# Performance work log

Measured on AMD Instinct MI355X. Metric: run time of the kernel, lower is better.

## Reference

```python
"""Hybrid diffusion / flow-matching backbone over latent tokens.

DEPTH layers, each: adaLN-modulated RMSNorm -> ONE combined input projection whose
columns are split among three parallel head groups (differential attention with 2-D
axial rotary | bidirectional HGRN2 gated linear recurrence | FNet 2-D Fourier mixing)
-> concatenation over head groups -> ONE output projection -> gated residual; then
adaLN-modulated RMSNorm -> gated ConvFFN -> gated residual. Context tokens form an
un-noised prefix processed by the same weights (modulated by c_ctx) and read only
context; latent tokens read context + latent.

Inputs:  x (BATCH, SEQ, D_MODEL), c (BATCH, D_MODEL), ctx (BATCH, CTX_LEN, D_MODEL),
         c_ctx (D_MODEL,), per-layer weights stacked over a leading DEPTH axis.
Output:  latent stream (BATCH, SEQ, D_MODEL) after the final RMSNorm.
"""
import math
import jax, jax.numpy as jnp
from jax import lax
import numpy as np

D_MODEL = 1024
BATCH = 8
SEQ = 2048
DEPTH = 2

GRID_W = 64
CTX_LEN = 256
N_HEADS_A = 4
DH_A = 64
DV_A = 2 * DH_A
WIDTH_A = N_HEADS_A * DV_A
N_HEADS_B = 4
DK_B = 64
DV_B = 64
WIDTH_BK = N_HEADS_B * DK_B
WIDTH_B = N_HEADS_B * DV_B
FN_GROUPS = 4
FN_GROUP_DIM = 64
WIDTH_C = FN_GROUPS * FN_GROUP_DIM
MIX_WIDTH = WIDTH_A + WIDTH_B + WIDTH_C
PROJ_SIZES = (WIDTH_A, WIDTH_A, WIDTH_A, WIDTH_BK, WIDTH_BK, WIDTH_BK, WIDTH_B, WIDTH_B, WIDTH_C)
PROJ_WIDTH = 3 * WIDTH_A + 3 * WIDTH_BK + 2 * WIDTH_B + WIDTH_C
D_FF = 2816
CONV_W = 3
Q_BLOCK = 128
CHUNK = 64
ROPE_BASE = 10000.0
EPS = 1e-6


def rms_norm(x, w):
    xf = x.astype(jnp.float32)
    y = xf * lax.rsqrt(jnp.mean(xf * xf, axis=-1, keepdims=True) + EPS)
    return (y * w.astype(jnp.float32)).astype(x.dtype)


def modulate(h, shift, scale):
    return h * (1 + scale) + shift


def flip(a):
    return jnp.flip(a, axis=1)


def axial_rope(rows):
    pos_r = jnp.repeat(jnp.arange(rows), GRID_W).astype(jnp.float32)
    pos_c = jnp.tile(jnp.arange(GRID_W), rows).astype(jnp.float32)
    half = DH_A // 2
    inv_freq = ROPE_BASE ** (-jnp.arange(0, half, 2, dtype=jnp.float32) / half)
    ang_r = pos_r[:, None] * inv_freq
    ang_c = pos_c[:, None] * inv_freq
    ang = jnp.concatenate([ang_r, ang_r, ang_c, ang_c], axis=-1)
    return jnp.cos(ang), jnp.sin(ang)


def _rotate_half(p):
    h = p.shape[-1] // 2
    return jnp.concatenate([-p[..., h:], p[..., :h]], axis=-1)


def apply_axial_rope(t, cos, sin):
    t_row, t_col = jnp.split(t, 2, axis=-1)
    rot = jnp.concatenate([_rotate_half(t_row), _rotate_half(t_col)], axis=-1)
    cos = cos[None, :, None, None, :]
    sin = sin[None, :, None, None, :]
    return (t * cos + rot * sin).astype(t.dtype)


def diff_attend(q, k, v, lam):
    s = jnp.einsum('bqhcd,bkhcd->bhcqk', q, k).astype(jnp.float32) * (DH_A ** -0.5)
    p = jax.nn.softmax(s, axis=-1)
    a = p[:, :, 0] - lam * p[:, :, 1]
    return jnp.einsum('bhqk,bkhd->bqhd', a, v.astype(jnp.float32))


def diff_attend_blocks(q, k, v, lam):
    b, l = q.shape[:2]
    nb = l // Q_BLOCK
    qb = q.reshape(b, nb, Q_BLOCK, N_HEADS_A, 2, DH_A).transpose(1, 0, 2, 3, 4, 5)
    o = lax.map(lambda blk: diff_attend(blk, k, v, lam), qb)
    return o.transpose(1, 0, 2, 3, 4).reshape(b, l, N_HEADS_A, DV_A)


def diff_head_norm(o, w, lam_init):
    b, l = o.shape[:2]
    return (rms_norm(o, w) * (1.0 - lam_init)).reshape(b, l, WIDTH_A)


def log_forget(z, lb):
    zf = z.astype(jnp.float32)
    return jnp.logaddexp(jnp.log(lb), jnp.log1p(-lb) + jax.nn.log_sigmoid(zf))


def hgrn_scan(q, k, v, logf, s0):
    b, l, h, _ = q.shape
    dv = v.shape[-1]
    nc = l // CHUNK

    def chunks(a):
        return a.reshape(b, nc, CHUNK, h, a.shape[-1]).transpose(1, 0, 3, 2, 4)

    lower = jnp.tril(jnp.ones((CHUNK, CHUNK), dtype=bool))[:, :, None]

    def step(state, blk):
        qc, kc, vc, gc = blk
        cum = jnp.cumsum(gc, axis=2)
        rel = jnp.where(lower, cum[:, :, :, None, :] - cum[:, :, None, :, :], -jnp.inf)
        scores = jnp.einsum('bhtd,bhsd,bhtsd->bhts', qc, kc, jnp.exp(rel))
        o = (jnp.einsum('bhts,bhsv->bhtv', scores, vc)
             + jnp.einsum('bhtd,bhdv->bhtv', qc * jnp.exp(cum), state))
        cum_end = cum[:, :, -1:, :]
        state = (jnp.exp(cum_end)[:, :, 0, :, None] * state
                 + jnp.einsum('bhsd,bhsv->bhdv', kc * jnp.exp(cum_end - cum), vc))
        return state, o

    state, o = lax.scan(step, s0, (chunks(q), chunks(k), chunks(v), chunks(logf)))
    return o.transpose(1, 0, 3, 2, 4).reshape(b, l, h, dv), state


def hgrn_final_state(k, v, logf):
    tail = flip(jnp.cumsum(flip(logf), axis=1)) - logf
    return jnp.einsum('blhk,blhv->bhkv', k * jnp.exp(tail), v)


def hgrn_bidir(m, s_fwd, s_bwd):
    o_f, st_f = hgrn_scan(m['qh'], m['kf'], m['vh'], m['gf'], s_fwd)
    o_b, st_b = hgrn_scan(flip(m['qh']), flip(m['kb']), flip(m['vh']), flip(m['gb']), s_bwd)
    return o_f + flip(o_b), st_f, st_b


def hgrn_out(o, og, w):
    b, l = o.shape[:2]
    return (rms_norm(o, w) * jax.nn.silu(og.astype(jnp.float32))).reshape(b, l, WIDTH_B)


def fourier_mix(u, w):
    b, l, _ = u.shape
    ug = u.astype(jnp.float32).reshape(b, l, FN_GROUPS, FN_GROUP_DIM)
    y = jnp.fft.fft2(ug, axes=(1, 3), norm='ortho').real.reshape(b, l, WIDTH_C)
    return y.astype(u.dtype) @ w


def conv_ffn(h, w_up, conv_w, conv_b, w_down):
    u = h @ w_up
    up = jnp.pad(u, ((0, 0), (1, 1), (0, 0)))
    u = up[:, :-2] * conv_w[0] + up[:, 1:-1] * conv_w[1] + up[:, 2:] * conv_w[2] + conv_b
    gate, val = jnp.split(u, 2, axis=-1)
    return (jax.nn.silu(gate) * val) @ w_down


def unpack(p, lb):
    b, l, _ = p.shape
    idx = np.cumsum(PROJ_SIZES)[:-1].tolist()
    qa, ka, va, qh, zf, zb, ih, gh, uf = jnp.split(p, idx, axis=-1)
    gf = log_forget(zf, lb[0]).reshape(b, l, N_HEADS_B, DK_B)
    gb = log_forget(zb, lb[1]).reshape(b, l, N_HEADS_B, DK_B)
    return {
        'qa': qa.reshape(b, l, N_HEADS_A, 2, DH_A),
        'ka': ka.reshape(b, l, N_HEADS_A, 2, DH_A),
        'va': va.reshape(b, l, N_HEADS_A, DV_A),
        'qh': qh.reshape(b, l, N_HEADS_B, DK_B).astype(jnp.float32),
        'gf': gf, 'gb': gb,
        'kf': -jnp.expm1(gf), 'kb': -jnp.expm1(gb),
        'vh': ih.reshape(b, l, N_HEADS_B, DV_B).astype(jnp.float32),
        'og': gh.reshape(b, l, N_HEADS_B, DV_B),
        'uf': uf,
    }


def merge(att, rec, four, w_out, dt):
    return jnp.concatenate([att.astype(dt), rec.astype(dt), four.astype(dt)], axis=-1) @ w_out


def setup_inputs(seed: int = 0) -> dict:
    key = jax.random.key(seed)
    ks = jax.random.split(key, 20)
    f32 = jnp.float32

    def nrm(k, shape, s):
        return s * jax.random.normal(k, shape, f32)

    return {
        'x': nrm(ks[0], (BATCH, SEQ, D_MODEL), 1.0),
        'c': nrm(ks[1], (BATCH, D_MODEL), 1.0),
        'ctx': nrm(ks[2], (BATCH, CTX_LEN, D_MODEL), 1.0),
        'c_ctx': nrm(ks[3], (D_MODEL,), 1.0),
        'w_ada': nrm(ks[4], (DEPTH, D_MODEL, 6 * D_MODEL), 0.5 * D_MODEL ** -0.5),
        'b_ada': nrm(ks[5], (DEPTH, 6 * D_MODEL), 0.02),
        'norm1_w': 1.0 + nrm(ks[6], (DEPTH, D_MODEL), 0.05),
        'norm2_w': 1.0 + nrm(ks[7], (DEPTH, D_MODEL), 0.05),
        'w_in': nrm(ks[8], (DEPTH, D_MODEL, PROJ_WIDTH), D_MODEL ** -0.5),
        'lam_qk': nrm(ks[9], (DEPTH, 4, DH_A), 0.1),
        'subln_w': 1.0 + nrm(ks[10], (DEPTH, DV_A), 0.05),
        'lb_param': nrm(ks[11], (DEPTH, 2, WIDTH_BK), 0.5),
        'hgrn_norm_w': 1.0 + nrm(ks[12], (DEPTH, DV_B), 0.05),
        'w_fnet': nrm(ks[13], (DEPTH, WIDTH_C, WIDTH_C), WIDTH_C ** -0.5),
        'w_out': nrm(ks[14], (DEPTH, MIX_WIDTH, D_MODEL), MIX_WIDTH ** -0.5),
        'w_up': nrm(ks[15], (DEPTH, D_MODEL, 2 * D_FF), D_MODEL ** -0.5),
        'conv_w': jnp.array([0.0, 1.0, 0.0], f32)[None, :, None] + nrm(ks[16], (DEPTH, CONV_W, 2 * D_FF), 0.2),
        'conv_b': nrm(ks[17], (DEPTH, 2 * D_FF), 0.02),
        'w_down': nrm(ks[18], (DEPTH, D_FF, D_MODEL), D_FF ** -0.5),
        'final_norm_w': 1.0 + nrm(ks[19], (D_MODEL,), 0.05),
    }


def reference(x, c, ctx, c_ctx, w_ada, b_ada, norm1_w, norm2_w, w_in, lam_qk, subln_w,
              lb_param, hgrn_norm_w, w_fnet, w_out, w_up, conv_w, conv_b, w_down, final_norm_w):
    b, l, _ = x.shape
    rows = l // GRID_W
    cos, sin = axial_rope(rows)
    lb_all = jnp.cumsum(jax.nn.softmax(lb_param.astype(jnp.float32), axis=0), axis=0)
    lb_all = lb_all - lb_all[0:1]
    c_act = jax.nn.silu(c)
    cc_act = jax.nn.silu(c_ctx)
    xc = ctx
    for li in range(DEPTH):
        last = li == DEPTH - 1
        dt = x.dtype
        mod = c_act @ w_ada[li] + b_ada[li]
        sh1, sc1, g1, sh2, sc2, g2 = jnp.split(mod[:, None, :], 6, axis=-1)
        mod_c = cc_act @ w_ada[li] + b_ada[li]
        sh1c, sc1c, g1c, sh2c, sc2c, g2c = jnp.split(mod_c[None, None, :], 6, axis=-1)
        lam_init = 0.8 - 0.6 * math.exp(-0.3 * li)
        lq1, lk1, lq2, lk2 = lam_qk[li].astype(jnp.float32)
        lam = jnp.exp(jnp.sum(lq1 * lk1)) - jnp.exp(jnp.sum(lq2 * lk2)) + lam_init

        m = unpack(modulate(rms_norm(x, norm1_w[li]), sh1, sc1) @ w_in[li], lb_all[li])
        mc = unpack(modulate(rms_norm(xc, norm1_w[li]), sh1c, sc1c) @ w_in[li], lb_all[li])

        k_all = jnp.concatenate([mc['ka'], apply_axial_rope(m['ka'], cos, sin)], axis=1)
        v_all = jnp.concatenate([mc['va'], m['va']], axis=1)
        att = diff_head_norm(diff_attend_blocks(apply_axial_rope(m['qa'], cos, sin), k_all, v_all, lam),
                             subln_w[li], lam_init)

        if last:
            s_f = hgrn_final_state(mc['kf'], mc['vh'], mc['gf'])
            s_b = hgrn_final_state(flip(mc['kb']), flip(mc['vh']), flip(mc['gb']))
        else:
            zeros = jnp.zeros((xc.shape[0], N_HEADS_B, DK_B, DV_B), jnp.float32)
            o_c, s_f, s_b = hgrn_bidir(mc, zeros, zeros)
        o_l, _, _ = hgrn_bidir(m, s_f, s_b)
        rec = hgrn_out(o_l, m['og'], hgrn_norm_w[li])

        four = fourier_mix(m['uf'], w_fnet[li])

        x = x + g1 * merge(att, rec, four, w_out[li], dt)
        x = x + g2 * conv_ffn(modulate(rms_norm(x, norm2_w[li]), sh2, sc2),
                              w_up[li], conv_w[li], conv_b[li], w_down[li])

        if not last:
            att_c = diff_head_norm(diff_attend(mc['qa'], mc['ka'], mc['va'], lam), subln_w[li], lam_init)
            rec_c = hgrn_out(o_c, mc['og'], hgrn_norm_w[li])
            four_c = fourier_mix(mc['uf'], w_fnet[li])
            xc = xc + g1c * merge(att_c, rec_c, four_c, w_out[li], dt)
            xc = xc + g2c * conv_ffn(modulate(rms_norm(xc, norm2_w[li]), sh2c, sc2c),
                                     w_up[li], conv_w[li], conv_b[li], w_down[li])
    return rms_norm(x, final_norm_w)
```

## Files before the change

kernel.hip:

```cpp
#include <hip/hip_runtime.h>
#include <hip/hip_cooperative_groups.h>
#include <cstdio>
#include <cstdint>
__device__ __forceinline__ int tid_opaque() { int t = threadIdx.x; asm volatile("" : "+v"(t)); return t; }
namespace pg8 {
#define PG8_LAS __attribute__((address_space(3)))
typedef unsigned short bf16_t;
typedef short bf16x8 __attribute__((ext_vector_type(8)));
typedef float f32x4 __attribute__((ext_vector_type(4)));
typedef unsigned u32x4 __attribute__((ext_vector_type(4)));
constexpr int BM = 256, BK = 64, HALF = 128, HTB = HALF * BK * 2  , STAGE_BYTES = 8 * HTB, NXCD = 8, WGM = 8;

__host__ __device__ __forceinline__ int lds_byte(int r, int c) { const int st = (r >> 4) * 2 + (c >> 5), rr = r & 15, cc = c & 31, ob = rr * 64 + cc * 2; return st * 1024 + (ob ^ (((ob >> 9) & 1) << 5)); }
__host__ __device__ __forceinline__ void stage_rc(int b, int& R, int& C) { const int st = b / 1024, sb = b % 1024, swz = sb ^ (((sb >> 9) & 1) << 5); R = (st >> 1) * 16 + swz / 64; C = (st & 1) * 32 + (swz % 64) / 2; }
__host__ __device__ __forceinline__ int perm32(int rho) { const int n = rho >> 4, i = rho & 15; return 8 * (i >> 2) + 4 * n + (i & 3); }

struct Unit { int pm, pn; };
struct Gemm { const bf16_t* A; const bf16_t* Bt; int M, N, K, pad; };

struct StaticOrder {
    int nM, nN, nwg, G, c;
    __host__ __device__ void init(int M, int N, int G_, int c_) { nM = M / BM; nN = N / BM; nwg = nM * nN; G = G_; c = c_; }
    __host__ __device__ bool next(int i, Unit& u) const {
        const long L = (long)i * G + c; if (L >= nwg) return false;
        int wgid = (int)L; { const int q = nwg / NXCD, r = nwg % NXCD, xcd = wgid % NXCD, off = wgid / NXCD; wgid = (xcd < r ? xcd * (q + 1) : r * (q + 1) + (xcd - r) * q) + off; }
        const int nig = WGM * nN, gid = wgid / nig, fm = gid * WGM, gsz = (nM - fm) < WGM ? (nM - fm) : WGM;
        u.pm = fm + ((wgid % nig) % gsz); u.pn = (wgid % nig) / gsz; return true;
    }
    __device__ __forceinline__ long a_off(int pm, size_t tstep) const { return (long)pm * (long)tstep; }
    __device__ __forceinline__ void a_ready(const Unit&) const {}
    __device__ __forceinline__ void done(const Unit&) const {}
};

template <class Epi, class Sched, bool ALIGN_EPI = false, bool SP2 = false>
__device__ __forceinline__ void gemm_phase(PG8_LAS unsigned char* lds, const Gemm g, const Sched& S, const Epi& E) {
    const int tid = tid_opaque(), wid = __builtin_amdgcn_readfirstlane(tid >> 6), lane = tid & 63, wr = wid >> 2, wc = wid & 3, fr = lane & 15, fq = lane >> 4;
    const int K = g.K, nt = K / BK;
    unsigned voffA[2], voffB[2];
#pragma unroll
    for (int i = 0; i < 2; ++i) { int R, C; stage_rc(tid * 16 + i * 8192, R, C); const int Rb = Epi::PERM ? ((R & ~31) + perm32(R & 31)) : R;
        voffA[i] = (unsigned)(R * K + C) * 2u; voffB[i] = (unsigned)(Rb * K + C) * 2u; }
    const size_t kstep = (size_t)(BK * 2);
    const size_t hstep = (size_t)HALF * K * 2;
    const size_t tstep = 2 * hstep;
    const unsigned ldsw = (unsigned)wid * 1024u;
    const int aoff = lds_byte(wr * 64 + fr, fq * 8), boff = lds_byte(wc * 32 + fr, fq * 8);
#define PG8_SA(b, h) (((b) * 2 + (h)) * HTB)
#define PG8_SB(b, h) ((4 + (b) * 2 + (h)) * HTB)
#define PG8_STAGE(bufoff, gbase, voff) do { _Pragma("unroll") for (int _i = 0; _i < 2; ++_i) \
        __builtin_amdgcn_global_load_lds((const unsigned*)((const char*)(gbase) + (voff)[_i]), (PG8_LAS unsigned*)(lds + (bufoff) + ldsw + _i * 8192), 16, 0, 0); } while (0)
#define PG8_LDA(dst, b, h) do { _Pragma("unroll") for (int m = 0; m < 4; ++m) _Pragma("unroll") for (int k = 0; k < 2; ++k) dst[m][k] = *(const PG8_LAS bf16x8*)(lds + PG8_SA(b, h) + aoff + m * 2048 + k * 1024); } while (0)
#define PG8_LDB(dst, b, h) do { _Pragma("unroll") for (int n = 0; n < 2; ++n) _Pragma("unroll") for (int k = 0; k < 2; ++k) dst[n][k] = *(const PG8_LAS bf16x8*)(lds + PG8_SB(b, h) + boff + n * 2048 + k * 1024); } while (0)
#define PG8_MMA(ai, bj, At, Bt) do { __builtin_amdgcn_s_setprio(1); _Pragma("unroll") for (int m = 0; m < 4; ++m) _Pragma("unroll") for (int n = 0; n < 2; ++n) _Pragma("unroll") for (int k = 0; k < 2; ++k) \
        acc[ai][bj][m][n] = __builtin_amdgcn_mfma_f32_16x16x32_bf16(Bt[n][k], At[m][k], acc[ai][bj][m][n], 0, 0, 0); __builtin_amdgcn_s_setprio(0); } while (0)
#define PG8_WAIT_V(n) asm volatile("s_waitcnt vmcnt(" #n ")" ::: "memory")
#define PG8_WAIT_L(n) asm volatile("s_waitcnt lgkmcnt(" #n ")" ::: "memory")
#define PG8_BAR __builtin_amdgcn_s_barrier()
#define PG8_SCHED __builtin_amdgcn_sched_barrier(0)
    Unit cur, nxt; int ui = 0;
    if (!S.next(0, cur)) return;
    f32x4 acc[2][2][4][2];
#pragma unroll
    for (int a = 0; a < 2; ++a)
#pragma unroll
        for (int b = 0; b < 2; ++b)
#pragma unroll
            for (int m = 0; m < 4; ++m)
#pragma unroll
                for (int n = 0; n < 2; ++n) acc[a][b][m][n] = (f32x4){0.f, 0.f, 0.f, 0.f};
    bf16x8 At[4][2], B0[2][2], B1[2][2];
    const char* cA = (const char*)g.A + S.a_off(cur.pm, tstep); const char* cB = (const char*)g.Bt + (size_t)cur.pn * tstep;
    S.a_ready(cur);
    if constexpr (SP2) {
        PG8_STAGE(PG8_SB(0, 0), cB, voffB); PG8_STAGE(PG8_SB(0, 1), cB + hstep, voffB); PG8_STAGE(PG8_SA(0, 0), cA, voffA); PG8_STAGE(PG8_SA(0, 1), cA + hstep, voffA);
        if (wr == 1) PG8_BAR;
        PG8_WAIT_V(2); PG8_BAR;
        PG8_STAGE(PG8_SB(1, 0), cB + kstep, voffB); PG8_STAGE(PG8_SA(1, 0), cA + kstep, voffA); PG8_STAGE(PG8_SB(1, 1), cB + hstep + kstep, voffB);
        PG8_WAIT_V(6); PG8_BAR;
    } else {
        PG8_STAGE(PG8_SB(0, 0), cB, voffB); PG8_STAGE(PG8_SA(0, 0), cA, voffA); PG8_STAGE(PG8_SB(0, 1), cB + hstep, voffB); PG8_STAGE(PG8_SA(0, 1), cA + hstep, voffA);
        if (wr == 1) PG8_BAR;
        PG8_WAIT_V(4); PG8_BAR;
        PG8_STAGE(PG8_SB(1, 0), cB + kstep, voffB); PG8_STAGE(PG8_SA(1, 0), cA + kstep, voffA); PG8_STAGE(PG8_SB(1, 1), cB + hstep + kstep, voffB);
        PG8_WAIT_V(6); PG8_BAR;
    }
    for (;;) {
        const bool has_next = S.next(ui + 1, nxt);
        const char* nA = has_next ? (const char*)g.A + S.a_off(nxt.pm, tstep) : cA; const char* nB = has_next ? (const char*)g.Bt + (size_t)nxt.pn * tstep : cB;
        for (int t = 0; t < nt; t += 2) {
            const bool last = (t == nt - 2);
            const char* a1 = cA + (size_t)(t + 1) * kstep;
            const char* a2 = last ? nA : cA + (size_t)(t + 2) * kstep; const char* b2 = last ? nB : cB + (size_t)(t + 2) * kstep;
            const char* a3 = a2 + kstep; const char* b3 = b2 + kstep;
            if (last && has_next) S.a_ready(nxt);
            if constexpr (SP2) {
            PG8_LDB(B0, 0, 0); PG8_LDB(B1, 0, 1); PG8_SCHED; PG8_LDA(At, 0, 0); PG8_STAGE(PG8_SA(1, 1), a1 + hstep, voffA);
            PG8_WAIT_V(8); PG8_WAIT_L(0); PG8_BAR; PG8_MMA(0, 0, At, B0); PG8_MMA(0, 1, At, B1); PG8_BAR; PG8_SCHED;
            PG8_LDA(At, 0, 1); PG8_STAGE(PG8_SB(0, 0), b2, voffB); PG8_STAGE(PG8_SB(0, 1), b2 + hstep, voffB); PG8_STAGE(PG8_SA(0, 0), a2, voffA);
            PG8_WAIT_V(8); PG8_WAIT_L(0); PG8_BAR; PG8_MMA(1, 0, At, B0); PG8_MMA(1, 1, At, B1); PG8_BAR; PG8_SCHED;
            PG8_LDB(B0, 1, 0); PG8_LDB(B1, 1, 1); PG8_SCHED; PG8_LDA(At, 1, 0); PG8_STAGE(PG8_SA(0, 1), a2 + hstep, voffA);
            PG8_WAIT_V(8); PG8_WAIT_L(0); PG8_BAR; PG8_MMA(0, 0, At, B0); PG8_MMA(0, 1, At, B1); PG8_BAR; PG8_SCHED;
            PG8_LDA(At, 1, 1); PG8_STAGE(PG8_SB(1, 0), b3, voffB); PG8_STAGE(PG8_SB(1, 1), b3 + hstep, voffB); PG8_STAGE(PG8_SA(1, 0), a3, voffA);
            PG8_WAIT_V(8); PG8_WAIT_L(0); PG8_BAR; PG8_MMA(1, 0, At, B0); PG8_MMA(1, 1, At, B1); PG8_BAR; PG8_SCHED;
            } else {
            PG8_LDB(B0, 0, 0); PG8_SCHED; PG8_LDA(At, 0, 0); PG8_STAGE(PG8_SA(1, 1), a1 + hstep, voffA);
            PG8_WAIT_L(8); PG8_BAR; PG8_WAIT_L(0); PG8_MMA(0, 0, At, B0); PG8_BAR; PG8_SCHED;
            PG8_LDB(B1, 0, 1); PG8_STAGE(PG8_SB(0, 0), b2, voffB);
            PG8_BAR; PG8_WAIT_L(0); PG8_MMA(0, 1, At, B1); PG8_BAR;
            PG8_LDA(At, 0, 1); PG8_STAGE(PG8_SA(0, 0), a2, voffA);
            PG8_BAR; PG8_WAIT_L(0); PG8_MMA(1, 0, At, B0); PG8_BAR; PG8_SCHED;
            PG8_STAGE(PG8_SB(0, 1), b2 + hstep, voffB);
            PG8_WAIT_V(6); PG8_BAR; PG8_MMA(1, 1, At, B1); PG8_BAR;
            PG8_LDB(B0, 1, 0); PG8_SCHED; PG8_LDA(At, 1, 0); PG8_STAGE(PG8_SA(0, 1), a2 + hstep, voffA);
            PG8_WAIT_L(8); PG8_BAR; PG8_WAIT_L(0); PG8_MMA(0, 0, At, B0); PG8_BAR; PG8_SCHED;
            PG8_LDB(B1, 1, 1); PG8_STAGE(PG8_SB(1, 0), b3, voffB);
            PG8_BAR; PG8_WAIT_L(0); PG8_MMA(0, 1, At, B1); PG8_BAR;
            PG8_LDA(At, 1, 1); PG8_STAGE(PG8_SA(1, 0), a3, voffA);
            PG8_BAR; PG8_WAIT_L(0); PG8_MMA(1, 0, At, B0); PG8_BAR; PG8_SCHED;
            PG8_STAGE(PG8_SB(1, 1), b3 + hstep, voffB);
            PG8_WAIT_V(6); PG8_BAR; PG8_MMA(1, 1, At, B1); PG8_BAR;
            }
        }
        if constexpr (ALIGN_EPI) { if (wr == 0) PG8_BAR; }
        if constexpr (!Epi::AFTER_DRAIN) { E(acc, cur, wr, wc, fr, fq); S.done(cur); }
        if (!has_next) break;
#pragma unroll
        for (int a = 0; a < 2; ++a)
#pragma unroll
            for (int b = 0; b < 2; ++b)
#pragma unroll
                for (int m = 0; m < 4; ++m)
#pragma unroll
                    for (int n = 0; n < 2; ++n) acc[a][b][m][n] = (f32x4){0.f, 0.f, 0.f, 0.f};
        cur = nxt; cA = nA; cB = nB; ++ui;
        if constexpr (ALIGN_EPI) { if (wr == 1) PG8_BAR; }
    }
    PG8_WAIT_V(0);
    if constexpr (!ALIGN_EPI) { if (wr == 0) PG8_BAR; }
    PG8_BAR;
    if constexpr (Epi::AFTER_DRAIN) { E.fused(acc, cur, wr, wc, fr, fq, lds, wid, lane); S.done(cur); }
#undef PG8_SA
#undef PG8_SB
#undef PG8_STAGE
#undef PG8_LDA
#undef PG8_LDB
#undef PG8_MMA
#undef PG8_WAIT_V
#undef PG8_WAIT_L
#undef PG8_BAR
#undef PG8_SCHED
}
}

using pg8::bf16_t; using pg8::bf16x8; using pg8::f32x4;
typedef float f32x16 __attribute__((ext_vector_type(16)));
typedef short s16x4 __attribute__((ext_vector_type(4)));
typedef unsigned u32x4 __attribute__((ext_vector_type(4)));
typedef unsigned u32x2 __attribute__((ext_vector_type(2)));
#define LAS __attribute__((address_space(3)))

constexpr int DM = 1024, NB = 8, SEQ = 2048, CTX = 256, MLAT = NB * SEQ, MCTX = NB * CTX, MTOT = MLAT + MCTX;
constexpr int PW = 3072, DFF = 2816, KEYS = SEQ + CTX, NCH = 36  ;
constexpr float EPS = 1e-6f;
constexpr float QSCALE = 0.125f * 1.4426950408889634f;

constexpr size_t MiB = 1u << 20;
constexpr size_t WS_CTL = 0;
constexpr size_t WS_MOD = 64 * 1024;
constexpr size_t WS_LAM = 512 * 1024;
constexpr size_t WS_LB = WS_LAM + 256;
constexpr size_t WS_ROPE = WS_LB + 4096;
constexpr size_t WS_STATS = 1 * MiB;
constexpr size_t WS_WIN = 4 * MiB;
constexpr size_t WS_WOUT = 16 * MiB;
constexpr size_t WS_WUP = 21 * MiB;
constexpr size_t WS_WDOWN = 32 * MiB;
constexpr size_t WS_DFT = 38 * MiB;
constexpr size_t WS_DFTC = 46 * MiB;
constexpr size_t WS_CTXX = 47 * MiB;
constexpr size_t WS_H = 55 * MiB;
constexpr size_t WS_QA = 91 * MiB;
constexpr size_t WS_KC = 109 * MiB;
constexpr size_t WS_VT = 127 * MiB;
constexpr size_t WS_QH = 145 * MiB;
constexpr size_t WS_VH = 154 * MiB;
constexpr size_t WS_OG = 163 * MiB;
constexpr size_t WS_UU = 172 * MiB;
constexpr size_t WS_GF = 181 * MiB;
constexpr size_t WS_GB = 199 * MiB;
constexpr size_t WS_L = 217 * MiB;
constexpr size_t WS_DC = 235 * MiB;
constexpr size_t WS_BT = 236 * MiB;
constexpr size_t WS_BTC = 244 * MiB;
constexpr size_t WS_FOLD = 245 * MiB;
constexpr size_t WS_G = 91 * MiB;
constexpr size_t WS_UCH = 190 * MiB;
constexpr size_t WS_END = 248 * MiB;

__device__ __forceinline__ bf16_t f2bf(float f) { unsigned u = __float_as_uint(f); return (bf16_t)((u + 0x7fffu + ((u >> 16) & 1u)) >> 16); }
__device__ __forceinline__ float bf2f(bf16_t h) { return __uint_as_float(((unsigned)h) << 16); }
__device__ __forceinline__ unsigned pk2(float lo, float hi) { return (unsigned)f2bf(lo) | ((unsigned)f2bf(hi) << 16); }
__device__ __forceinline__ float silu_f(float v) { return v / (1.f + __expf(-v)); }
__device__ __forceinline__ float wave_sum(float v) {
#pragma unroll
    for (int o = 1; o < 64; o <<= 1) v += __shfl_xor(v, o);
    return v;
}

template <class F> __device__ __forceinline__ void epi_for_each(const f32x4 (&acc)[2][2][4][2], const pg8::Unit& u, int wr, int wc, int fr, int fq, F f) {
#pragma unroll
    for (int ai = 0; ai < 2; ++ai)
#pragma unroll
        for (int m = 0; m < 4; ++m) { const int row = u.pm * 256 + ai * 128 + wr * 64 + m * 16 + fr;
#pragma unroll
            for (int bj = 0; bj < 2; ++bj) { const int col = u.pn * 256 + bj * 128 + wc * 32 + fq * 8;
                float v[8];
#pragma unroll
                for (int e = 0; e < 4; ++e) { v[e] = acc[ai][bj][m][0][e]; v[4 + e] = acc[ai][bj][m][1][e]; }
                f(row, col, v); } }
}
__device__ __forceinline__ void store8_bf16(bf16_t* p, const float* v) { u32x4 w; w.x = pk2(v[0], v[1]); w.y = pk2(v[2], v[3]); w.z = pk2(v[4], v[5]); w.w = pk2(v[6], v[7]); *(u32x4*)p = w; }

struct EpiStoreBf16 {
    static constexpr bool PERM = true, AFTER_DRAIN = false;
    bf16_t* O; int ldc, pad;
    __device__ __forceinline__ void operator()(const f32x4 (&acc)[2][2][4][2], const pg8::Unit& u, int wr, int wc, int fr, int fq) const {
        epi_for_each(acc, u, wr, wc, fr, fq, [&](int row, int col, float* v) __attribute__((always_inline)) { store8_bf16(O + (size_t)row * ldc + col, v); });
    }
};
struct EpiDft {
    static constexpr bool PERM = true, AFTER_DRAIN = false;
    bf16_t* MIX; int rowbase, L;
    __device__ __forceinline__ void operator()(const f32x4 (&acc)[2][2][4][2], const pg8::Unit& u, int wr, int wc, int fr, int fq) const {
        epi_for_each(acc, u, wr, wc, fr, fq, [&](int row, int col, float* v) __attribute__((always_inline)) { const int b = col >> 8, ch = col & 255; store8_bf16(MIX + (size_t)(rowbase + b * L + row) * DM + 768 + ch, v); });
    }
};
struct EpiResid {
    static constexpr bool PERM = true, AFTER_DRAIN = false;
    const float* xin_lat; const float* xin_ctx; float* xout_lat; float* xout_ctx; const float* mod; int goff, pad;
    __device__ __forceinline__ void operator()(const f32x4 (&acc)[2][2][4][2], const pg8::Unit& u, int wr, int wc, int fr, int fq) const {
        const bool ctx = u.pm >= 64; const float* gv = mod + (size_t)(ctx ? 8 : (u.pm >> 3)) * 6144 + goff;
        const float* xi = ctx ? xin_ctx - (size_t)MLAT * DM : xin_lat; float* xo = ctx ? xout_ctx - (size_t)MLAT * DM : xout_lat;
        epi_for_each(acc, u, wr, wc, fr, fq, [&](int row, int col, float* v) __attribute__((always_inline)) {
            const size_t off = (size_t)row * DM + col; const f32x4 g0 = *(const f32x4*)(gv + col), g1 = *(const f32x4*)(gv + col + 4);
            const f32x4 x0 = *(const f32x4*)(xi + off), x1 = *(const f32x4*)(xi + off + 4); f32x4 o0, o1;
            for (int e = 0; e < 4; ++e) { o0[e] = x0[e] + g0[e] * v[e]; o1[e] = x1[e] + g1[e] * v[4 + e]; }
            *(f32x4*)(xo + off) = o0; *(f32x4*)(xo + off + 4) = o1; });
    }
};
__device__ __forceinline__ float log_forget(float z, float lb) {
    const float e = __expf(-fabsf(z)), r = __builtin_amdgcn_rcpf(1.f + e);
    if (lb <= 0.f) { const float l1p = e < 0.01f ? e * (1.f - e * (0.5f - e * 0.33333333f)) : __logf(1.f + e); return fminf(z, 0.f) - l1p; }
    const float k = (1.f - lb) * (z >= 0.f ? e * r : r);
    return k < 0.01f ? -k * (1.f + k * (0.5f + k * 0.33333333f)) : __logf(1.f - k);
}
struct EpiInProj {
    static constexpr bool PERM = true, AFTER_DRAIN = false;
    bf16_t *QA, *KC, *VT, *QH, *VH, *OG, *UU; float *GF, *GB; const float* rope; const float* lb;
    __device__ __forceinline__ void operator()(const f32x4 (&acc)[2][2][4][2], const pg8::Unit& u, int wr, int wc, int fr, int fq) const {
        const int pn = u.pn; const bool ctx = u.pm >= 64;
        if (pn < 4) {
            epi_for_each(acc, u, wr, wc, fr, fq, [&](int row, int col, float* v) __attribute__((always_inline)) {
                int b, t; if (ctx) { const int rc = row - MLAT; b = rc >> 8; t = rc & 255; } else { b = row >> 11; t = row & 2047; }
                if (!ctx) {
                    const int cl = col & 63, gi = cl >> 5, i0 = cl & 31, j0 = i0 & 15; const bool second = i0 >= 16;
                    const int pos = gi ? (t & 63) : (t >> 6);
                    const float* ct = rope + pos * 16 + j0; const f32x4 c0 = *(const f32x4*)ct, c1 = *(const f32x4*)(ct + 4), s0 = *(const f32x4*)(ct + 1024), s1 = *(const f32x4*)(ct + 1028);
#pragma unroll
                    for (int e = 0; e < 8; ++e) { const float pr = __shfl_xor(v[e], 32); const float cs = e < 4 ? c0[e & 3] : c1[e & 3], sn = e < 4 ? s0[e & 3] : s1[e & 3]; v[e] = second ? v[e] * cs + pr * sn : v[e] * cs - pr * sn; }
                }
                if (pn < 2) {
#pragma unroll
                    for (int e = 0; e < 8; ++e) v[e] *= QSCALE;
                    store8_bf16(QA + (size_t)row * 512 + col, v);
                } else store8_bf16(KC + (size_t)(b * KEYS + (ctx ? t : CTX + t)) * 512 + (col - 512), v);
                asm volatile("" ::: "memory"); });
        } else if (pn < 6) {
            epi_for_each(acc, u, wr, wc, fr, fq, [&](int row, int col, float* v) __attribute__((always_inline)) {
                int b, t; if (ctx) { const int rc = row - MLAT; b = rc >> 8; t = rc & 255; } else { b = row >> 11; t = row & 2047; }
                const int cc = col - 1024, hh = cc >> 7, dv = cc & 127, key = ctx ? t : CTX + t;
                bf16_t* p = VT + ((size_t)((b * 4 + hh) * 128 + dv)) * KEYS + key;
#pragma unroll
                for (int e = 0; e < 8; ++e) p[(size_t)e * KEYS] = f2bf(v[e]);
                asm volatile("" ::: "memory"); });
        } else if (pn == 7 || pn == 8) {
            const float* lbp0 = lb + (pn == 7 ? 0 : 256) - (pn == 7 ? 1792 : 2048); float* G0 = (pn == 7 ? GF : GB) - (pn == 7 ? 1792 : 2048);
            epi_for_each(acc, u, wr, wc, fr, fq, [&](int row, int col, float* v) __attribute__((always_inline)) {
                const float* lbp = lbp0 + col; float* G = G0 + (size_t)row * 256 + col;
                (void)lbp; f32x4 o0, o1;
#pragma unroll
                for (int e = 0; e < 4; ++e) { o0[e] = v[e]; o1[e] = v[4 + e]; }
                *(f32x4*)G = o0; *(f32x4*)(G + 4) = o1;
                asm volatile("" ::: "memory"); });
        } else {
            bf16_t* dst = pn == 6 ? QH : pn == 9 ? VH : pn == 10 ? OG : UU; const int c0 = pn * 256; const bool act = pn == 10;
            epi_for_each(acc, u, wr, wc, fr, fq, [&](int row, int col, float* v) __attribute__((always_inline)) {
                if (act) {
#pragma unroll
                    for (int e = 0; e < 8; ++e) v[e] = silu_f(v[e]);
                }
                store8_bf16(dst + (size_t)row * 256 + (col - c0), v);
                asm volatile("" ::: "memory"); });
        }
    }
};

constexpr int KS_STRIDE = 272, VS_STRIDE = 136;
struct AttnArgs { const bf16_t* QA; const bf16_t* KC; const bf16_t* VT; float* STATS; bf16_t* MIX; const float* lamp; const float* subw; int nlat, nunits; };
template <int PASS> __device__ __forceinline__ void attn_unit(unsigned char* lds, const AttnArgs& A, int unit) {
    const int tid = tid_opaque(), lane = tid & 63, wid = tid >> 6, r32 = lane & 31, hi = lane >> 5;
    int b, h, qrow0, nkeys;
    if (unit < A.nlat) { b = unit >> 5; h = (unit >> 3) & 3; qrow0 = b * SEQ + (unit & 7) * 256; nkeys = KEYS; }
    else { const int uc = unit - A.nlat; b = uc >> 2; h = uc & 3; qrow0 = MLAT + b * CTX; nkeys = CTX; }
    unsigned char* Ks = lds; unsigned char* Vs = lds + 64 * KS_STRIDE;
    const int qrow = qrow0 + wid * 32 + r32;
    bf16x8 qf[2][4];
    { const bf16_t* qp = A.QA + (size_t)qrow * 512 + h * 128 + hi * 8;
#pragma unroll
      for (int c = 0; c < 2; ++c)
#pragma unroll
          for (int s = 0; s < 4; ++s) qf[c][s] = *(const bf16x8*)(qp + c * 64 + s * 16); }
    const float lam = A.lamp[0];
    float m0 = -1e30f, m1 = -1e30f, l0 = 0.f, l1 = 0.f, nM0 = 0.f, nM1 = 0.f;
    f32x16 O[4];
    if (PASS == 2) { nM0 = -A.STATS[(size_t)qrow * 8 + h * 2]; nM1 = -A.STATS[(size_t)qrow * 8 + h * 2 + 1];
#pragma unroll
        for (int d = 0; d < 4; ++d)
#pragma unroll
            for (int r = 0; r < 16; ++r) O[d][r] = 0.f; }
    const bf16_t* kbase = A.KC + (size_t)b * KEYS * 512 + h * 128;
    const bf16_t* vbase = A.VT + (size_t)((b * 4 + h) * 128) * KEYS;
    for (int t0 = 0; t0 < nkeys; t0 += 64) {
        __syncthreads();
#pragma unroll
        for (int i = 0; i < 2; ++i) { const int idx = tid + 512 * i, row = idx >> 4, ch = idx & 15;
            *(u32x4*)(Ks + row * KS_STRIDE + ch * 16) = *(const u32x4*)(kbase + (size_t)(t0 + row) * 512 + ch * 8); }
        if (PASS == 2) {
#pragma unroll
            for (int i = 0; i < 2; ++i) { const int idx = tid + 512 * i, row = idx >> 3, ch = idx & 7;
                const u32x4 w = *(const u32x4*)(vbase + (size_t)row * KEYS + t0 + ch * 8);
                u32x2 a, c2; a.x = w.x; a.y = w.y; c2.x = w.z; c2.y = w.w;
                *(u32x2*)(Vs + row * VS_STRIDE + ch * 16) = a; *(u32x2*)(Vs + row * VS_STRIDE + ch * 16 + 8) = c2; }
        }
        __syncthreads();
#pragma unroll
        for (int kb = 0; kb < 2; ++kb) {
            f32x16 S0, S1;
#pragma unroll
            for (int r = 0; r < 16; ++r) { S0[r] = nM0; S1[r] = nM1; }
            const unsigned char* kp = Ks + (kb * 32 + r32) * KS_STRIDE + hi * 16;
#pragma unroll
            for (int s = 0; s < 4; ++s) {
                const bf16x8 k0 = *(const bf16x8*)(kp + s * 32), k1 = *(const bf16x8*)(kp + 128 + s * 32);
                S0 = __builtin_amdgcn_mfma_f32_32x32x16_bf16(k0, qf[0][s], S0, 0, 0, 0);
                S1 = __builtin_amdgcn_mfma_f32_32x32x16_bf16(k1, qf[1][s], S1, 0, 0, 0);
            }
            if (PASS == 1) {
                float x0 = S0[0], x1 = S1[0];
#pragma unroll
                for (int r = 1; r < 16; ++r) { x0 = fmaxf(x0, S0[r]); x1 = fmaxf(x1, S1[r]); }
                x0 = fmaxf(x0, __shfl_xor(x0, 32)); x1 = fmaxf(x1, __shfl_xor(x1, 32));
                const float n0 = fmaxf(m0, x0), n1 = fmaxf(m1, x1);
                float a0 = 0.f, a1 = 0.f;
#pragma unroll
                for (int r = 0; r < 16; ++r) { a0 += __builtin_amdgcn_exp2f(S0[r] - n0); a1 += __builtin_amdgcn_exp2f(S1[r] - n1); }
                l0 = l0 * __builtin_amdgcn_exp2f(m0 - n0) + a0; l1 = l1 * __builtin_amdgcn_exp2f(m1 - n1) + a1; m0 = n0; m1 = n1;
            } else {
                bf16x8 pa[2];
#pragma unroll
                for (int sp = 0; sp < 2; ++sp) { float a[8];
#pragma unroll
                    for (int j = 0; j < 8; ++j) a[j] = __builtin_amdgcn_exp2f(S0[8 * sp + j]) - lam * __builtin_amdgcn_exp2f(S1[8 * sp + j]);
                    u32x4 w; w.x = pk2(a[0], a[1]); w.y = pk2(a[2], a[3]); w.z = pk2(a[4], a[5]); w.w = pk2(a[6], a[7]);
                    pa[sp] = __builtin_bit_cast(bf16x8, w); }
#pragma unroll
                for (int d = 0; d < 4; ++d)
#pragma unroll
                    for (int sp = 0; sp < 2; ++sp) {
                        const unsigned char* vp = Vs + (d * 32 + r32) * VS_STRIDE + (kb * 32 + 16 * sp + 4 * hi) * 2;
                        const s16x4 lo = *(const s16x4*)vp, hh = *(const s16x4*)(vp + 16);
                        const bf16x8 vf = (bf16x8){lo[0], lo[1], lo[2], lo[3], hh[0], hh[1], hh[2], hh[3]};
                        O[d] = __builtin_amdgcn_mfma_f32_32x32x16_bf16(vf, pa[sp], O[d], 0, 0, 0);
                    }
            }
        }
    }
    if (PASS == 1) {
        l0 += __shfl_xor(l0, 32); l1 += __shfl_xor(l1, 32);
        if (hi == 0) { A.STATS[(size_t)qrow * 8 + h * 2] = m0 + __log2f(l0); A.STATS[(size_t)qrow * 8 + h * 2 + 1] = m1 + __log2f(l1); }
    } else {
        float ss = 0.f;
#pragma unroll
        for (int d = 0; d < 4; ++d)
#pragma unroll
            for (int r = 0; r < 16; ++r) ss += O[d][r] * O[d][r];
        ss += __shfl_xor(ss, 32);
        const float sc = rsqrtf(ss * (1.f / 128.f) + EPS) * A.lamp[2];
        bf16_t* op = A.MIX + (size_t)qrow * DM + h * 128;
#pragma unroll
        for (int d = 0; d < 4; ++d)
#pragma unroll
            for (int g = 0; g < 4; ++g) { const int dv = d * 32 + 8 * g + 4 * hi; const f32x4 w = *(const f32x4*)(A.subw + dv);
                u32x2 pk; pk.x = pk2(O[d][4 * g] * sc * w[0], O[d][4 * g + 1] * sc * w[1]); pk.y = pk2(O[d][4 * g + 2] * sc * w[2], O[d][4 * g + 3] * sc * w[3]);
                *(u32x2*)(op + dv) = pk; }
    }
}

struct P {
    const float *x, *c, *ctx, *c_ctx, *w_ada, *b_ada, *norm1_w, *norm2_w, *w_in, *lam_qk, *subln_w, *lb_param, *hgrn_norm_w, *w_fnet, *w_out, *w_up, *conv_w, *conv_b, *w_down, *final_norm_w;
    float* out; unsigned char* ws;
};
#define WSP(T, off) ((T*)(p.ws + (off)))

__device__ __forceinline__ void small_tables(const P& p) {
    const int tid = tid_opaque(); float* lam_out = WSP(float, WS_LAM); float* lb_out = WSP(float, WS_LB); float* rope = WSP(float, WS_ROPE);
    if (tid < 2) {
        const float* q = p.lam_qk + tid * 256; float s1 = 0.f, s2 = 0.f;
        for (int i = 0; i < 64; ++i) { s1 += q[i] * q[64 + i]; s2 += q[128 + i] * q[192 + i]; }
        const float lam_init = 0.8f - 0.6f * expf(-0.3f * (float)tid);
        lam_out[tid] = expf(s1) - expf(s2) + lam_init; lam_out[2 + tid] = 1.f - lam_init;
    }
    for (int i = tid; i < 512; i += 512) { const float p0 = p.lb_param[i], p1 = p.lb_param[512 + i]; lb_out[i] = 0.f; lb_out[512 + i] = 1.f / (1.f + expf(p0 - p1)); }
    for (int i = tid; i < 1024; i += 512) { const int pos = i >> 4, j = i & 15; const double f = pow(10000.0, -(double)j / 16.0), a = (double)pos * f; rope[i] = (float)cos(a); rope[1024 + i] = (float)sin(a); }
}
__device__ __forceinline__ void adaln_unit(const P& p, unsigned char* lds, int unit) {
    float (*cs)[1024] = (float (*)[1024])lds; float (*red)[9][64] = (float (*)[9][64])(lds + 9 * 1024 * 4);
    const int tid = tid_opaque(), li = unit / 96, nb = unit % 96, n = nb * 64 + (tid & 63), ks = tid >> 6; float* mod = WSP(float, WS_MOD);
    __syncthreads();
    for (int i = tid; i < 9 * 1024; i += 512) { const int r = i >> 10, k = i & 1023; const float v = r < 8 ? p.c[r * 1024 + k] : p.c_ctx[k]; cs[r][k] = silu_f(v); }
    __syncthreads();
    float acc[9];
#pragma unroll
    for (int r = 0; r < 9; ++r) acc[r] = 0.f;
    const float* W = p.w_ada + (size_t)li * 1024 * 6144 + n;
#pragma unroll 4
    for (int k = ks * 128; k < ks * 128 + 128; ++k) { const float w = W[(size_t)k * 6144];
#pragma unroll
        for (int r = 0; r < 9; ++r) acc[r] += cs[r][k] * w; }
#pragma unroll
    for (int r = 0; r < 9; ++r) red[ks][r][tid & 63] = acc[r];
    __syncthreads();
    for (int i = tid; i < 9 * 64; i += 512) { const int r = i >> 6, nn = i & 63; float s = p.b_ada[li * 6144 + nb * 64 + nn];
        for (int q = 0; q < 8; ++q) s += red[q][r][nn];
        mod[((size_t)li * 9 + r) * 6144 + nb * 64 + nn] = s; }
}
__device__ __forceinline__ void transpose_unit(const float* W, int N, bf16_t* WT, int KT, int nt64, int unit, int upperm, unsigned char* lds) {
    float (*t)[65] = (float (*)[65])lds;
    const int tid = tid_opaque(), k0 = (unit / nt64) * 32, n0 = (unit % nt64) * 64;
    __syncthreads();
    { const int tx = tid & 63, ty = tid >> 6; const int np = n0 + tx; int col = np;
      if (upperm) { const int tile = np >> 8, w = np & 255; col = w < 128 ? tile * 128 + w : DFF + tile * 128 + (w - 128); }
#pragma unroll
      for (int i = ty; i < 32; i += 8) t[i][tx] = W[(size_t)(k0 + i) * N + col]; }
    __syncthreads();
    { const int kx = tid & 31, ny = tid >> 5;
#pragma unroll
      for (int i = ny; i < 64; i += 16) WT[(size_t)(n0 + i) * KT + k0 + kx] = f2bf(t[kx][i]); }
}
__device__ __forceinline__ void fold_unit(const P& p, unsigned char* lds, int unit) {
    float (*wf)[256] = (float (*)[256])lds;
    const int tid = tid_opaque(), li = unit >> 7, it = (unit >> 4) & 7, nt = unit & 15, i0 = it * 32, n0 = nt * 64;
    __syncthreads();
    for (int i = tid; i < 32 * 256; i += 512) wf[i >> 8][i & 255] = p.w_fnet[((size_t)li * 256 + i0 + (i >> 8)) * 256 + (i & 255)];
    __syncthreads();
    const int ii = tid >> 4, n4 = (tid & 15) * 4; const float* wo = p.w_out + ((size_t)li * 1024 + 768) * 1024 + n0 + n4;
    f32x4 s = {0.f, 0.f, 0.f, 0.f};
    for (int j = 0; j < 256; ++j) { const f32x4 w = *(const f32x4*)(wo + (size_t)j * 1024); const float a = wf[ii][j]; s[0] += a * w[0]; s[1] += a * w[1]; s[2] += a * w[2]; s[3] += a * w[3]; }
    bf16_t* o = WSP(bf16_t, WS_WOUT) + (size_t)li * DM * DM + (size_t)(n0 + n4) * DM + 768 + i0 + ii;
#pragma unroll
    for (int e = 0; e < 4; ++e) o[(size_t)e * DM] = f2bf(s[e]);
}
__device__ __forceinline__ void dftgen_elem(bf16_t* A, int L, int idx) {
    const int lp = idx / L, kk = idx % L, h = L / 2; const int k = kk <= h ? kk : kk - h;
    const int ph = (int)(((long)k * lp) % L);
    float s, c; sincospif(2.0f * (float)ph / (float)L, &s, &c);
    const float sc = rsqrtf((float)L);
    A[idx] = f2bf(kk <= h ? c * sc : -s * sc);
}
constexpr int TU_WIN = (DM / 32) * (PW / 64), TU_WOUT = (768 / 32) * (DM / 64), TU_WUP = (DM / 32) * (2 * DFF / 64), TU_WDOWN = (DFF / 32) * (DM / 64);
__device__ __forceinline__ void ffn_weight_units(const P& p, unsigned char* lds, int li, int u) {
    if (u < TU_WUP) transpose_unit(p.w_up + (size_t)li * DM * 2 * DFF, 2 * DFF, WSP(bf16_t, WS_WUP), DM, 2 * DFF / 64, u, 1, lds);
    else transpose_unit(p.w_down + (size_t)li * DFF * DM, DM, WSP(bf16_t, WS_WDOWN), DFF, DM / 64, u - TU_WUP, 0, lds);
}
__device__ __forceinline__ void ph_prologue(const P& p, unsigned char* lds) {
    const int G = gridDim.x, bid = blockIdx.x;
    if (bid == G - 1) small_tables(p);
    for (int u = bid; u < 192; u += G) adaln_unit(p, lds, u);
    for (int u = bid; u < 256; u += G) fold_unit(p, lds, u);
    constexpr int NT = 2 * TU_WIN + 2 * TU_WOUT + TU_WUP + TU_WDOWN;
    for (int u = bid; u < NT; u += G) {
        int r = u;
        if (r < 2 * TU_WIN) { const int li = r / TU_WIN; transpose_unit(p.w_in + (size_t)li * DM * PW, PW, WSP(bf16_t, WS_WIN) + (size_t)li * PW * DM, DM, PW / 64, r % TU_WIN, 0, lds); continue; } r -= 2 * TU_WIN;
        if (r < 2 * TU_WOUT) { const int li = r / TU_WOUT; transpose_unit(p.w_out + (size_t)li * DM * DM, DM, WSP(bf16_t, WS_WOUT) + (size_t)li * DM * DM, DM, DM / 64, r % TU_WOUT, 0, lds); continue; } r -= 2 * TU_WOUT;
        ffn_weight_units(p, lds, 0, r);
    }
    for (int i = bid * 512 + tid_opaque(); i < SEQ * SEQ; i += G * 512) dftgen_elem(WSP(bf16_t, WS_DFT), SEQ, i);
    for (int i = bid * 512 + tid_opaque(); i < CTX * CTX; i += G * 512) dftgen_elem(WSP(bf16_t, WS_DFTC), CTX, i);
}

__device__ __forceinline__ void ph_normmod(const float* xlat, const float* xctx, const float* w, const float* mod, bf16_t* H, int shoff, int nrows) {
    const int lane = tid_opaque() & 63, wv = tid_opaque() >> 6;
    for (int row = blockIdx.x * 8 + wv; row < nrows; row += gridDim.x * 8) {
        const float* src = row < MLAT ? xlat + (size_t)row * DM : xctx + (size_t)(row - MLAT) * DM;
        const float* mv = mod + (size_t)(row < MLAT ? (row >> 11) : 8) * 6144 + shoff;
        f32x4 v[4]; float ss = 0.f;
#pragma unroll
        for (int j = 0; j < 4; ++j) { v[j] = *(const f32x4*)(src + (lane + 64 * j) * 4); ss += v[j][0] * v[j][0] + v[j][1] * v[j][1] + v[j][2] * v[j][2] + v[j][3] * v[j][3]; }
        const float rstd = rsqrtf(wave_sum(ss) * (1.f / DM) + EPS);
#pragma unroll
        for (int j = 0; j < 4; ++j) { const int c = (lane + 64 * j) * 4;
            const f32x4 wv4 = *(const f32x4*)(w + c), sh = *(const f32x4*)(mv + c), sc = *(const f32x4*)(mv + 1024 + c);
            float o[4];
#pragma unroll
            for (int e = 0; e < 4; ++e) o[e] = (v[j][e] * rstd * wv4[e]) * (1.f + sc[e]) + sh[e];
            u32x2 pk; pk.x = pk2(o[0], o[1]); pk.y = pk2(o[2], o[3]);
            *(u32x2*)(H + (size_t)row * DM + c) = pk; }
    }
}
__device__ __forceinline__ void ph_finalnorm(float* x, const float* w, int nrows) {
    const int lane = tid_opaque() & 63, wv = tid_opaque() >> 6;
    for (int row = blockIdx.x * 8 + wv; row < nrows; row += gridDim.x * 8) {
        float* src = x + (size_t)row * DM;
        f32x4 v[4]; float ss = 0.f;
#pragma unroll
        for (int j = 0; j < 4; ++j) { v[j] = *(const f32x4*)(src + (lane + 64 * j) * 4); ss += v[j][0] * v[j][0] + v[j][1] * v[j][1] + v[j][2] * v[j][2] + v[j][3] * v[j][3]; }
        const float rstd = rsqrtf(wave_sum(ss) * (1.f / DM) + EPS);
#pragma unroll
        for (int j = 0; j < 4; ++j) { const int c = (lane + 64 * j) * 4; const f32x4 wv4 = *(const f32x4*)(w + c);
            f32x4 o; for (int e = 0; e < 4; ++e) o[e] = v[j][e] * rstd * wv4[e];
            *(f32x4*)(src + c) = o; }
    }
}

template <class Epi> __device__ __forceinline__ void ph_gemm(unsigned char* lds, const pg8::Gemm& g, const Epi& E) {
    pg8::StaticOrder S; S.init(g.M, g.N, (int)gridDim.x, (int)blockIdx.x);
    pg8::gemm_phase<Epi, pg8::StaticOrder, true, true>((LAS unsigned char*)lds, g, S, E);
}

constexpr int LS = 72;
__device__ __forceinline__ int hg_row(int b, int dir, int cs, int i) {
    int q = cs * 64 + i;
    if (q < CTX) return MLAT + b * CTX + (dir ? CTX - 1 - q : q);
    q -= CTX; return b * SEQ + (dir ? SEQ - 1 - q : q);
}
__device__ __forceinline__ f32x4 mm_tile(const bf16_t* A, const bf16_t* Bt, int tm, int tn, int lane, f32x4 acc) {
    const int r = lane & 15, q = lane >> 4;
#pragma unroll
    for (int ks = 0; ks < 2; ++ks) {
        const bf16x8 a = *(const bf16x8*)(A + (tm * 16 + r) * LS + ks * 32 + q * 8), b = *(const bf16x8*)(Bt + (tn * 16 + r) * LS + ks * 32 + q * 8);
        acc = __builtin_amdgcn_mfma_f32_16x16x32_bf16(a, b, acc, 0, 0, 0);
    }
    return acc;
}
struct HgArgs { const bf16_t* QH; const bf16_t* VH; const bf16_t* OG; const float* GF; const float* GB; bf16_t* L; float* DC; bf16_t* MIX; const float* wn; const float* lb; };
__device__ __forceinline__ void ph_hgrn_h1(unsigned char* lds, const HgArgs& A, int nunits) {
    bf16_t* K2t = (bf16_t*)lds; bf16_t* Vt = K2t + 64 * LS; float (*part)[64] = (float (*)[64])(lds + 2 * 64 * LS * 2);
    const int tid = tid_opaque(), lane = tid & 63, wid = tid >> 6, d = tid & 63, p8 = tid >> 6;
    for (int unit = blockIdx.x; unit < nunits; unit += gridDim.x) {
        const int seq = unit / NCH, cs = unit % NCH, dir = seq & 1, bh = seq >> 1, b = bh >> 2, h = bh & 3;
        const float* G = dir ? A.GB : A.GF; const float lbv = A.lb[dir * 256 + h * 64 + d];
        float g[8], c[8]; int rows[8];
#pragma unroll
        for (int e = 0; e < 8; ++e) { rows[e] = hg_row(b, dir, cs, 8 * p8 + e); g[e] = log_forget(G[(size_t)rows[e] * 256 + h * 64 + d], lbv); }
        c[0] = g[0];
#pragma unroll
        for (int e = 1; e < 8; ++e) c[e] = c[e - 1] + g[e];
        __syncthreads();
        part[p8][d] = c[7];
        __syncthreads();
        float off = 0.f, tot = 0.f;
#pragma unroll
        for (int q = 0; q < 8; ++q) { const float x = part[q][d]; tot += x; if (q < p8) off += x; }
#pragma unroll
        for (int e = 0; e < 8; ++e) { const float cc = c[e] + off; const float k = -expm1f(g[e]); K2t[d * LS + 8 * p8 + e] = f2bf(k * __expf(tot - cc)); }
#pragma unroll
        for (int e = 0; e < 8; ++e) Vt[d * LS + 8 * p8 + e] = A.VH[(size_t)rows[e] * 256 + h * 64 + d];
        if (p8 == 0) A.DC[(size_t)unit * 64 + d] = __expf(tot);
        __syncthreads();
        const int tm = wid >> 1; bf16_t* Lp = A.L + (size_t)unit * 4096;
#pragma unroll
        for (int j = 0; j < 2; ++j) { const int tn = 2 * (wid & 1) + j; f32x4 acc = {0.f, 0.f, 0.f, 0.f};
            acc = mm_tile(Vt, K2t, tm, tn, lane, acc);
#pragma unroll
            for (int r = 0; r < 4; ++r) Lp[(tm * 16 + 4 * (lane >> 4) + r) * 64 + tn * 16 + (lane & 15)] = f2bf(acc[r]); }
    }
}
__device__ __forceinline__ void ph_hgrn_scan(bf16_t* L, const float* DC) {
    for (int idx = blockIdx.x * 512 + tid_opaque(); idx < 64 * 4096; idx += gridDim.x * 512) {
        const int seq = idx >> 12, e = idx & 4095, d = e & 63;
        float S = 0.f;
        for (int cs = 0; cs < NCH; ++cs) { const size_t o = ((size_t)seq * NCH + cs) * 4096 + e; const float lv = bf2f(L[o]); L[o] = f2bf(S); S = DC[((size_t)seq * NCH + cs) * 64 + d] * S + lv; }
    }
}
__device__ __forceinline__ void ph_hgrn_h3(unsigned char* lds, const HgArgs& A, int nlat, int nunits) {
    bf16_t* Q1 = (bf16_t*)lds; bf16_t* K1 = Q1 + 64 * LS; bf16_t* Q2 = K1 + 64 * LS; bf16_t* Vt = Q2 + 64 * LS; bf16_t* St = Vt + 64 * LS; bf16_t* Sm = St + 64 * LS;
    float (*part)[64] = (float (*)[64])(lds + 6 * 64 * LS * 2); float (*Ol)[65] = (float (*)[65])(lds + 6 * 64 * LS * 2 + 8 * 64 * 4);
    const int tid = tid_opaque(), lane = tid & 63, wid = tid >> 6, d = tid & 63, p8 = tid >> 6;
    for (int unit = blockIdx.x; unit < nunits; unit += gridDim.x) {
        int b, h, J; bool ctx;
        if (unit < nlat) { ctx = false; b = unit >> 7; h = (unit >> 5) & 3; J = unit & 31; } else { const int uc = unit - nlat; ctx = true; b = uc >> 4; h = (uc >> 2) & 3; J = uc & 3; }
        for (int dir = 0; dir < 2; ++dir) {
            const int cs = ctx ? (dir ? 3 - J : J) : (dir ? 4 + 31 - J : 4 + J);
            const int seq = (b * 4 + h) * 2 + dir; const float* G = dir ? A.GB : A.GF; const float lbv = A.lb[dir * 256 + h * 64 + d];
            float g[8], c[8]; int rows[8];
#pragma unroll
            for (int e = 0; e < 8; ++e) { rows[e] = hg_row(b, dir, cs, 8 * p8 + e); g[e] = log_forget(G[(size_t)rows[e] * 256 + h * 64 + d], lbv); }
            c[0] = g[0];
#pragma unroll
            for (int e = 1; e < 8; ++e) c[e] = c[e - 1] + g[e];
            __syncthreads();
            part[p8][d] = c[7];
            __syncthreads();
            float off = 0.f, R = 0.f;
#pragma unroll
            for (int q = 0; q < 8; ++q) { const float x = part[q][d]; if (q < 4) R += x; if (q < p8) off += x; }
            const bf16_t* Sp = A.L + ((size_t)seq * NCH + cs) * 4096;
#pragma unroll
            for (int e = 0; e < 8; ++e) { const int i = 8 * p8 + e; const float cc = c[e] + off, k = -expm1f(g[e]), q = bf2f(A.QH[(size_t)rows[e] * 256 + h * 64 + d]);
                Q1[i * LS + d] = f2bf(q * __expf(cc - R)); K1[i * LS + d] = f2bf(k * __expf(R - cc)); Q2[i * LS + d] = f2bf(q * __expf(cc));
                Vt[d * LS + i] = A.VH[(size_t)rows[e] * 256 + h * 64 + d];
                St[i * LS + d] = Sp[i * 64 + d]; }
            __syncthreads();
            const int tm = wid >> 1, q4 = lane >> 4, r16 = lane & 15;
#pragma unroll
            for (int j = 0; j < 2; ++j) { const int tn = 2 * (wid & 1) + j; f32x4 acc = {0.f, 0.f, 0.f, 0.f};
                acc = mm_tile(Q1, K1, tm, tn, lane, acc);
#pragma unroll
                for (int r = 0; r < 4; ++r) { const int t = tm * 16 + 4 * q4 + r, s = tn * 16 + r16; Sm[t * LS + s] = f2bf(s <= t ? acc[r] : 0.f); } }
            __syncthreads();
#pragma unroll
            for (int j = 0; j < 2; ++j) { const int tn = 2 * (wid & 1) + j; f32x4 acc = {0.f, 0.f, 0.f, 0.f};
                acc = mm_tile(Sm, Vt, tm, tn, lane, acc);
                acc = mm_tile(Q2, St, tm, tn, lane, acc);
#pragma unroll
                for (int r = 0; r < 4; ++r) { const int t = tm * 16 + 4 * q4 + r, v = tn * 16 + r16;
                    if (dir == 0) Ol[t][v] = acc[r]; else Ol[63 - t][v] += acc[r]; } }
            __syncthreads();
        }
        {
            const int tk = tid >> 3, v0 = (tid & 7) * 8; const int row = ctx ? MLAT + b * CTX + J * 64 + tk : b * SEQ + J * 64 + tk;
            float o[8], ss = 0.f;
#pragma unroll
            for (int e = 0; e < 8; ++e) { o[e] = Ol[tk][v0 + e]; ss += o[e] * o[e]; }
            ss += __shfl_xor(ss, 1); ss += __shfl_xor(ss, 2); ss += __shfl_xor(ss, 4);
            const float rstd = rsqrtf(ss * (1.f / 64.f) + EPS);
            const u32x4 ogw = *(const u32x4*)(A.OG + (size_t)row * 256 + h * 64 + v0);
            const unsigned og[4] = {ogw.x, ogw.y, ogw.z, ogw.w};
#pragma unroll
            for (int e = 0; e < 8; ++e) { const float gt = __uint_as_float((e & 1) ? (og[e >> 1] & 0xffff0000u) : (og[e >> 1] << 16)); o[e] = o[e] * rstd * A.wn[v0 + e] * gt; }
            store8_bf16(A.MIX + (size_t)row * DM + 512 + h * 64 + v0, o);
        }
    }
}

__device__ __forceinline__ void dftprep_unit(unsigned char* lds, const bf16_t* UU, int rowbase, int L, bf16_t* Bt, int unit) {
    float (*F)[256] = (float (*)[256])lds; float (*T)[64] = (float (*)[64])(lds + 32 * 256 * 4);
    const int tid = tid_opaque(), ntile = L / 32, b = unit / ntile, k0 = (unit % ntile) * 32, hL = L / 2;
    __syncthreads();
    if (tid < 64) { float s, c; sincospif((float)tid / 32.f, &s, &c); T[0][tid] = c * 0.125f; T[1][tid] = s * 0.125f; }
    for (int i = tid; i < 32 * 256; i += 512) { const int r = i >> 8, ch = i & 255, kk = k0 + r; const int k = kk <= hL ? kk : kk - hL;
        const float a = bf2f(UU[(size_t)(rowbase + b * L + k) * 256 + ch]);
        float f;
        if (k == 0 || k == hL) f = a; else { const float bb = bf2f(UU[(size_t)(rowbase + b * L + L - k) * 256 + ch]); f = kk <= hL ? a + bb : a - bb; }
        F[r][ch] = f; }
    __syncthreads();
    const int ch = tid >> 1, half = tid & 1, g = ch >> 6, cp = ch & 63;
    float o[16];
#pragma unroll
    for (int i = 0; i < 16; ++i) o[i] = 0.f;
    for (int c = 0; c < 64; ++c) { const int ph = (c * cp) & 63; const float tc = T[0][ph], ts = T[1][ph];
#pragma unroll
        for (int i = 0; i < 16; ++i) { const int r = 16 * half + i; o[i] += F[r][g * 64 + c] * ((k0 + r) <= hL ? tc : ts); } }
    bf16_t* op = Bt + (size_t)(b * 256 + ch) * L + k0 + 16 * half;
    store8_bf16(op, o); store8_bf16(op + 8, o + 8);
}

__device__ __forceinline__ void ph_convgate(const bf16_t* U, int nrows, int seqlen, const float* conv_w, const float* conv_b, bf16_t* G, int grow0) {
    for (int idx = blockIdx.x * 512 + tid_opaque(); idx < nrows * 352; idx += gridDim.x * 512) {
        const int r = idx / 352, j0 = (idx % 352) * 8;
        const int t = r % seqlen; const bool hp = t > 0, hn = t < seqlen - 1;
        const int cg = (j0 >> 7) * 256 + (j0 & 127), cv = cg + 128;
        float og[8];
        const bf16_t* up = U + (size_t)r * 5632;
        u32x4 z; z.x = z.y = z.z = z.w = 0u;
        const u32x4 g1 = *(const u32x4*)(up + cg), v1 = *(const u32x4*)(up + cv);
        const u32x4 g0 = hp ? *(const u32x4*)(up - 5632 + cg) : z, v0 = hp ? *(const u32x4*)(up - 5632 + cv) : z;
        const u32x4 g2 = hn ? *(const u32x4*)(up + 5632 + cg) : z, v2 = hn ? *(const u32x4*)(up + 5632 + cv) : z;
        const unsigned G0[4] = {g0.x, g0.y, g0.z, g0.w}, G1[4] = {g1.x, g1.y, g1.z, g1.w}, G2[4] = {g2.x, g2.y, g2.z, g2.w};
        const unsigned V0[4] = {v0.x, v0.y, v0.z, v0.w}, V1[4] = {v1.x, v1.y, v1.z, v1.w}, V2[4] = {v2.x, v2.y, v2.z, v2.w};
#pragma unroll
        for (int e = 0; e < 8; ++e) {
            const int jg = j0 + e, jv = DFF + j0 + e;
#define UNPK(W) __uint_as_float((e & 1) ? (W[e >> 1] & 0xffff0000u) : (W[e >> 1] << 16))
            const float a = conv_w[jg] * UNPK(G0) + conv_w[2 * DFF + jg] * UNPK(G1) + conv_w[4 * DFF + jg] * UNPK(G2) + conv_b[jg];
            const float c = conv_w[jv] * UNPK(V0) + conv_w[2 * DFF + jv] * UNPK(V1) + conv_w[4 * DFF + jv] * UNPK(V2) + conv_b[jv];
#undef UNPK
            og[e] = silu_f(a) * c;
        }
        store8_bf16(G + (size_t)(grow0 + r) * DFF + j0, og);
    }
}


extern __shared__ __attribute__((aligned(16))) unsigned char g_lds[];
constexpr int LDS_XB = pg8::STAGE_BYTES;
constexpr int LDS_EDGE = pg8::STAGE_BYTES + 256;
constexpr int LDS_BYTES = LDS_EDGE + 17 * 2 * 256 * 2;
constexpr int UP_LAT_TILES = NB * 9;
struct UpOrder : pg8::StaticOrder {
    __device__ __forceinline__ long a_off(int pm, size_t) const { const int row0 = pm < UP_LAT_TILES ? (pm / 9) * SEQ + 254 * (pm % 9) - 1 : MLAT + (pm - UP_LAT_TILES) * CTX; return (long)row0 * (DM * 2); }
};
__device__ __forceinline__ float dpp_shr1(float v) { return __builtin_bit_cast(float, __builtin_amdgcn_update_dpp(0, __builtin_bit_cast(int, v), 0x111, 0xf, 0xf, true)); }
__device__ __forceinline__ float dpp_shl1(float v) { return __builtin_bit_cast(float, __builtin_amdgcn_update_dpp(0, __builtin_bit_cast(int, v), 0x101, 0xf, 0xf, true)); }
struct EpiConvGate {
    static constexpr bool PERM = true, AFTER_DRAIN = false;
    bf16_t* G; const float* cw; const float* cb;
    __device__ __forceinline__ void operator()(const f32x4 (&acc)[2][2][4][2], const pg8::Unit& u, int wr, int wc, int fr, int fq) const {
        LAS unsigned char* eb = (LAS unsigned char*)g_lds + LDS_EDGE;
        int seqrow0, tbase, seqlen, rlo, rhi;
        if (u.pm < UP_LAT_TILES) { const int s = u.pm / 9, t = u.pm % 9; seqrow0 = s * SEQ; tbase = 254 * t - 1; seqlen = SEQ; rlo = 1; rhi = 254; }
        else { seqrow0 = MLAT + (u.pm - UP_LAT_TILES) * CTX; tbase = 0; seqlen = CTX; rlo = 0; rhi = 255; }
        const int colw = wc * 32 + fq * 8;
        unsigned ebo = (unsigned)((4 * wr * 2 * 256 + colw) * 2); asm volatile("" : "+v"(ebo));
        LAS unsigned char* const ebl = eb + ebo; LAS unsigned char* const ebw = ebl + (fr == 15 ? 512 : 0);
        if (fr == 0 || fr == 15) {
            const int which = fr == 15 ? 1 : 0;
#pragma unroll
            for (int ai = 0; ai < 2; ++ai)
#pragma unroll
                for (int m = 0; m < 4; ++m) {
#pragma unroll
                    for (int bj = 0; bj < 2; ++bj) { u32x4 w; w.x = pk2(acc[ai][bj][m][0][0], acc[ai][bj][m][0][1]); w.y = pk2(acc[ai][bj][m][0][2], acc[ai][bj][m][0][3]);
                        w.z = pk2(acc[ai][bj][m][1][0], acc[ai][bj][m][1][1]); w.w = pk2(acc[ai][bj][m][1][2], acc[ai][bj][m][1][3]);
                        *(LAS u32x4*)(ebw + ((8 * ai + m) * 2 * 256 + bj * 128) * 2) = w; } }
        }
        asm volatile("s_waitcnt lgkmcnt(0)" ::: "memory"); __builtin_amdgcn_s_barrier(); asm volatile("" ::: "memory");
#pragma unroll
        for (int n = 0; n < 2; ++n) {
            const int j = u.pn * 128 + colw + 4 * n;
            const f32x4 g0 = *(const f32x4*)(cw + j), g1 = *(const f32x4*)(cw + 2 * DFF + j), g2 = *(const f32x4*)(cw + 4 * DFF + j), gb = *(const f32x4*)(cb + j);
            const f32x4 v0 = *(const f32x4*)(cw + DFF + j), v1 = *(const f32x4*)(cw + 3 * DFF + j), v2 = *(const f32x4*)(cw + 5 * DFF + j), vb = *(const f32x4*)(cb + DFF + j);
#pragma unroll
            for (int ai = 0; ai < 2; ++ai)
#pragma unroll
                for (int m = 0; m < 4; ++m) {
                    const int blk = 8 * ai + 4 * wr + m, r = 16 * blk + fr, tpos = tbase + r;
                    constexpr int dummy = 0; (void)dummy; const int lb = 8 * ai + m;
                    const u32x2 pg = *(const LAS u32x2*)(ebl + (((lb - 1) * 2 + 1) * 256 + 4 * n) * 2), pv = *(const LAS u32x2*)(ebl + (((lb - 1) * 2 + 1) * 256 + 128 + 4 * n) * 2);
                    const u32x2 ng = *(const LAS u32x2*)(ebl + (((lb + 1) * 2 + 0) * 256 + 4 * n) * 2), nv = *(const LAS u32x2*)(ebl + (((lb + 1) * 2 + 0) * 256 + 128 + 4 * n) * 2);
                    const bool first = tpos == 0, lastp = tpos == seqlen - 1;
                    float o[4];
#pragma unroll
                    for (int e = 0; e < 4; ++e) {
                        const float cg = acc[ai][0][m][n][e], cv = acc[ai][1][m][n][e];
                        const unsigned wpg = e < 2 ? pg.x : pg.y, wpv = e < 2 ? pv.x : pv.y, wng = e < 2 ? ng.x : ng.y, wnv = e < 2 ? nv.x : nv.y;
                        const float epg = __uint_as_float((e & 1) ? (wpg & 0xffff0000u) : (wpg << 16)), epv = __uint_as_float((e & 1) ? (wpv & 0xffff0000u) : (wpv << 16));
                        const float eng = __uint_as_float((e & 1) ? (wng & 0xffff0000u) : (wng << 16)), env = __uint_as_float((e & 1) ? (wnv & 0xffff0000u) : (wnv << 16));
                        float sg = dpp_shr1(cg), sv = dpp_shr1(cv), lg = dpp_shl1(cg), lv = dpp_shl1(cv);
                        asm volatile("" : "+v"(sg), "+v"(sv), "+v"(lg), "+v"(lv));
                        float pgv = fr == 0 ? epg : sg, pvv = fr == 0 ? epv : sv;
                        float ngv = fr == 15 ? eng : lg, nvv = fr == 15 ? env : lv;
                        if (first) { pgv = 0.f; pvv = 0.f; }
                        if (lastp) { ngv = 0.f; nvv = 0.f; }
                        const float a = g0[e] * pgv + g1[e] * cg + g2[e] * ngv + gb[e];
                        const float c = v0[e] * pvv + v1[e] * cv + v2[e] * nvv + vb[e];
                        o[e] = silu_f(a) * c;
                    }
                    asm volatile("" : "+v"(o[0]), "+v"(o[1]), "+v"(o[2]), "+v"(o[3]));
                    if (r >= rlo && r <= rhi && tpos < seqlen) { u32x2 pk; pk.x = pk2(o[0], o[1]); pk.y = pk2(o[2], o[3]); *(u32x2*)(G + (size_t)(seqrow0 + tpos) * DFF + j) = pk; }
                    asm volatile("" ::: "memory");
                }
        }
    }
};

#define XB_TMO      128
#define XB_XCNT(j)  (256  + 64 * (j))
#define XB_XSUB(j)  (1280 + 64 * (j))
#define XB_XGEN(j)  (2304 + 64 * (j))
#define XB_TOP      3328
#define XB_TOPGEN   3392
#define XCD_BAR_WORDS 3456
#define XB_SPIN_CAP (1u << 18)

__device__ __forceinline__ unsigned xb_ld(unsigned* p)              { return __hip_atomic_load(p, __ATOMIC_RELAXED, __HIP_MEMORY_SCOPE_AGENT); }
__device__ __forceinline__ unsigned xb_add(unsigned* p, unsigned v) { return __hip_atomic_fetch_add(p, v, __ATOMIC_RELAXED, __HIP_MEMORY_SCOPE_AGENT); }
__device__ __forceinline__ unsigned xb_xcc_id() { return (unsigned)__builtin_amdgcn_s_getreg((3 << 11) | 20) & 0xFu; }
#define XB_SPIN(cond, bar) do { unsigned _sp = 0; while (cond) { __builtin_amdgcn_s_sleep(1); \
    if ((++_sp & 255u) == 0u) { if (xb_ld(&(bar)[XB_TMO])) break; if (_sp > XB_SPIN_CAP) { atomicAdd(&(bar)[XB_TMO], 1u); break; } } } } while (0)

struct XcdBarrier {
    unsigned* bar; unsigned x;
    volatile LAS unsigned* st;
};

__device__ __forceinline__ XcdBarrier xcd_barrier_post(unsigned* bar, volatile LAS unsigned* st) {
    XcdBarrier b; b.bar = bar; b.x = xb_xcc_id(); b.st = st;
    if (threadIdx.x == 0) (void)xb_add(&bar[XB_XCNT(b.x)], 1u);
    return b;
}
__device__ __forceinline__ void xcd_barrier_complete(unsigned* bar, unsigned x, unsigned& nloc, unsigned& nx) {
    const unsigned G = gridDim.x * gridDim.y * gridDim.z;
    unsigned sum, cnt, mine, sp = 0u;
    for (;;) {
        sum = 0u; cnt = 0u; mine = 0u;
#pragma unroll
        for (unsigned j = 0; j < 16; ++j) { const unsigned c = xb_ld(&bar[XB_XCNT(j)]); sum += c; cnt += (c > 0u) ? 1u : 0u; mine = (j == x) ? c : mine; }
        if (sum == G) break;
        __builtin_amdgcn_s_sleep(1);
        if ((++sp & 255u) == 0u) { if (xb_ld(&bar[XB_TMO])) break; if (sp > XB_SPIN_CAP) { atomicAdd(&bar[XB_TMO], 1u); break; } }
    }
    nloc = mine > 0u ? mine : 1u; nx = cnt > 0u ? cnt : 1u;
}

__device__ __forceinline__ void xcd_barrier(const XcdBarrier& b) {
    asm volatile("s_waitcnt vmcnt(0)" ::: "memory");
    __syncthreads();
    if (threadIdx.x == 0) {
        unsigned* bar = b.bar;
        __builtin_amdgcn_s_waitcnt(0);
        unsigned nloc = b.st[0], nx = b.st[1];
        if (nloc == 0u) { xcd_barrier_complete(bar, b.x, nloc, nx); b.st[0] = nloc; b.st[1] = nx; }
        const unsigned old = xb_add(&bar[XB_XSUB(b.x)], 1u);
        const unsigned gen = old / nloc;
        if (old + 1u == (gen + 1u) * nloc) {
            __builtin_amdgcn_fence(__ATOMIC_RELEASE, "agent");
            asm volatile("s_waitcnt vmcnt(0)" ::: "memory");
            const unsigned og = xb_add(&bar[XB_TOP], 1u);
            const unsigned tg = og / nx;
            if (og + 1u == (tg + 1u) * nx) xb_add(&bar[XB_TOPGEN], 1u);
            else XB_SPIN(xb_ld(&bar[XB_TOPGEN]) == tg, bar);
            __builtin_amdgcn_fence(__ATOMIC_ACQUIRE, "agent");
            xb_add(&bar[XB_XGEN(b.x)], 1u);
            asm volatile("s_waitcnt vmcnt(0)" ::: "memory");
        } else {
            XB_SPIN(xb_ld(&bar[XB_XGEN(b.x)]) == gen, bar);
            __builtin_amdgcn_fence(__ATOMIC_ACQUIRE, "agent");
            asm volatile("s_waitcnt vmcnt(0)" ::: "memory");
        }
    }
    __syncthreads();
}

#define REP_PRO 1
#define REP_NORM 1
#define REP_INPROJ 1
#define REP_A1 1
#define REP_H1 1
#define REP_PREP 1
#define REP_A2 1
#define REP_DFT 1
#define REP_H3 1
#define REP_UP 1
#define REP_CG 1
#define REP_SYNC 1
namespace cg = cooperative_groups;

__global__ void __launch_bounds__(512, 2) mega_fwd(P p) {
    unsigned char* const lds = g_lds;
    cg::grid_group grid = cg::this_grid();
    float* out = p.out;
    float* MOD = WSP(float, WS_MOD); float* LAM = WSP(float, WS_LAM); float* LB = WSP(float, WS_LB); float* ROPE = WSP(float, WS_ROPE); float* STATS = WSP(float, WS_STATS);
    bf16_t* WIN = WSP(bf16_t, WS_WIN); bf16_t* WOUT = WSP(bf16_t, WS_WOUT); bf16_t* WUP = WSP(bf16_t, WS_WUP); bf16_t* WDOWN = WSP(bf16_t, WS_WDOWN);
    bf16_t* DFT = WSP(bf16_t, WS_DFT); bf16_t* DFTC = WSP(bf16_t, WS_DFTC); float* CTXX = WSP(float, WS_CTXX); bf16_t* H = WSP(bf16_t, WS_H); bf16_t* MIX = H;
    bf16_t* QA = WSP(bf16_t, WS_QA); bf16_t* KC = WSP(bf16_t, WS_KC); bf16_t* VT = WSP(bf16_t, WS_VT); bf16_t* QH = WSP(bf16_t, WS_QH); bf16_t* VH = WSP(bf16_t, WS_VH);
    bf16_t* OG = WSP(bf16_t, WS_OG); bf16_t* UU = WSP(bf16_t, WS_UU); float* GF = WSP(float, WS_GF); float* GB = WSP(float, WS_GB);
    bf16_t* LBUF = WSP(bf16_t, WS_L); float* DC = WSP(float, WS_DC); bf16_t* BT = WSP(bf16_t, WS_BT); bf16_t* BTC = WSP(bf16_t, WS_BTC);
    bf16_t* GBUF = WSP(bf16_t, WS_G); bf16_t* UCH = WSP(bf16_t, WS_UCH);
    const int G = gridDim.x, bid = blockIdx.x;
    if (tid_opaque() < 64) ((LAS unsigned*)(lds + LDS_XB))[tid_opaque()] = 0u;
    __syncthreads();
    const XcdBarrier bar = xcd_barrier_post(WSP(unsigned, WS_CTL), (volatile LAS unsigned*)(lds + LDS_XB));

    for (int rep = 0; rep < REP_PRO; ++rep) ph_prologue(p, lds);
    grid.sync();
    for (int li = 0; li < 2; ++li) {
        const bool last = li == 1; const float* mod = MOD + (size_t)li * 9 * 6144;
        const float* xl = li == 0 ? p.x : (const float*)out; const float* xc = li == 0 ? p.ctx : (const float*)CTXX;
        for (int rep = 0; rep < REP_NORM; ++rep) ph_normmod(xl, xc, p.norm1_w + li * DM, mod, H, 0, MTOT);
        if (li == 1) for (int u = bid; u < TU_WUP + TU_WDOWN; u += G) ffn_weight_units(p, lds, 1, u);
        xcd_barrier(bar);
        { pg8::Gemm g{H, WIN + (size_t)li * PW * DM, MTOT, PW, DM, 0}; EpiInProj E{QA, KC, VT, QH, VH, OG, UU, GF, GB, ROPE, LB + li * 512}; for (int rep = 0; rep < REP_INPROJ; ++rep) ph_gemm(lds, g, E); }
        xcd_barrier(bar);
        const AttnArgs AA{QA, KC, VT, STATS, MIX, LAM + li, p.subln_w + li * 128, 256, last ? 256 : 288};
        const HgArgs HA{QH, VH, OG, GF, GB, LBUF, DC, MIX, p.hgrn_norm_w + li * 64, LB + li * 512};
        for (int rep = 0; rep < REP_A1; ++rep) for (int u = bid; u < AA.nunits; u += G) attn_unit<1>(lds, AA, u);
        __syncthreads();
        for (int rep = 0; rep < REP_H1; ++rep) ph_hgrn_h1(lds, HA, 64 * NCH);
        for (int rep = 0; rep < REP_PREP; ++rep) for (int u = bid; u < NB * SEQ / 32; u += G) dftprep_unit(lds, UU, 0, SEQ, BT, u);
        if (!last) for (int u = bid; u < NB * CTX / 32; u += G) dftprep_unit(lds, UU, MLAT, CTX, BTC, u);
        xcd_barrier(bar);
        for (int rep = 0; rep < REP_A2; ++rep) for (int u = bid; u < AA.nunits; u += G) attn_unit<2>(lds, AA, u);
        ph_hgrn_scan(LBUF, DC);
        __syncthreads();
        { pg8::Gemm g{DFT, BT, SEQ, NB * 256, SEQ, 0}; EpiDft E{MIX, 0, SEQ}; for (int rep = 0; rep < REP_DFT; ++rep) ph_gemm(lds, g, E); }
        if (!last) { pg8::Gemm g{DFTC, BTC, CTX, NB * 256, CTX, 0}; EpiDft E{MIX, MLAT, CTX}; ph_gemm(lds, g, E); }
        xcd_barrier(bar);
        for (int rep = 0; rep < REP_H3; ++rep) ph_hgrn_h3(lds, HA, 1024, last ? 1024 : 1024 + 128);
        for (int rep = 0; rep < REP_SYNC; ++rep) xcd_barrier(bar);
        const int Mff = last ? MLAT : MTOT;
        { pg8::Gemm g{MIX, WOUT + (size_t)li * DM * DM, Mff, DM, DM, 0}; EpiResid E{xl, xc, out, CTXX, mod, 2048, 0}; ph_gemm(lds, g, E); }
        xcd_barrier(bar);
        ph_normmod(out, CTXX, p.norm2_w + li * DM, mod, H, 3072, Mff);
        xcd_barrier(bar);
        { const int ntile = last ? UP_LAT_TILES : UP_LAT_TILES + NB;
          pg8::Gemm g{H, WUP, ntile * 256, 2 * DFF, DM, 0}; EpiConvGate E{GBUF, p.conv_w + (size_t)li * 3 * 2 * DFF, p.conv_b + (size_t)li * 2 * DFF};
          UpOrder S; S.init(g.M, g.N, G, bid);
          for (int rep = 0; rep < REP_UP; ++rep) pg8::gemm_phase<EpiConvGate, UpOrder, true, true>((LAS unsigned char*)lds, g, S, E); }
        xcd_barrier(bar);
        { pg8::Gemm g{GBUF, WDOWN, Mff, DM, DFF, 0}; EpiResid E{out, CTXX, out, CTXX, mod, 5120, 0}; ph_gemm(lds, g, E); }
        xcd_barrier(bar);
    }
    ph_finalnorm(out, p.final_norm_w, MLAT);
}

extern "C" void kernel_launch(void* const* d_in, const int* in_sizes, int n_in, void* d_out, int out_size, void* d_ws, size_t ws_size, hipStream_t stream) {
    static int grid = 0;
    if (grid == 0) {
        if (n_in != 20 || ws_size < WS_END || out_size != MLAT * DM) { fprintf(stderr, "kernel_launch: unexpected sizes (n_in %d, ws %zu, out %d)\n", n_in, ws_size, out_size); grid = -1; return; }
        int dev = 0, cus = 0, per_cu = 0;
        (void)hipGetDevice(&dev); (void)hipDeviceGetAttribute(&cus, hipDeviceAttributeMultiprocessorCount, dev);
        (void)hipFuncSetAttribute((const void*)mega_fwd, hipFuncAttributeMaxDynamicSharedMemorySize, LDS_BYTES);
        if (hipOccupancyMaxActiveBlocksPerMultiprocessor(&per_cu, (const void*)mega_fwd, 512, LDS_BYTES) != hipSuccess || per_cu < 1) { fprintf(stderr, "kernel_launch: occupancy query failed (%d)\n", per_cu); per_cu = 1; }
        (void)hipGetLastError();
        if (per_cu > 1) per_cu = 1;
        grid = cus * per_cu;
    }
    if (grid < 0) return;
    if (hipMemsetAsync(d_ws, 0, 64 * 1024, stream) != hipSuccess) { fprintf(stderr, "kernel_launch: hipMemsetAsync failed\n"); return; }
    P p{};
    const float** pp = (const float**)&p;
    for (int i = 0; i < 20; ++i) pp[i] = (const float*)d_in[i];
    p.out = (float*)d_out; p.ws = (unsigned char*)d_ws;
    void* args[] = {&p};
    hipError_t e = hipLaunchCooperativeKernel((const void*)mega_fwd, dim3(grid), dim3(512), args, LDS_BYTES, stream);
    if (e != hipSuccess) fprintf(stderr, "kernel_launch: cooperative launch failed: %s (grid %d)\n", hipGetErrorString(e), grid);
}
```

Measured before the change: 2.715 ms.

## Fuse two-pass attention, double-buffer K/V, use MFMA DFT prep, prefetch HGRN loads

Differential attention now computes the softmax statistics and the output in a single unit instead of two separate phases. V is stored row-major and read with transposing LDS loads, and K/V tiles are double-buffered with register prefetch. The DFT prep stage switches from scalar FMA to MFMA with precomputed bf16 twiddle tables. The HGRN chunk phases prefetch the next unit's global loads. pk2 uses the hardware bf16 convert. The STATS round trip and one grid phase are removed, at the cost of more LDS per attention unit and bf16 rounding of the DFT inputs and twiddles.

```diff
diff --git a/kernel.hip b/kernel.hip
--- a/kernel.hip
+++ b/kernel.hip
@@ -199,7 +199,8 @@
 
 __device__ __forceinline__ bf16_t f2bf(float f) { unsigned u = __float_as_uint(f); return (bf16_t)((u + 0x7fffu + ((u >> 16) & 1u)) >> 16); }
 __device__ __forceinline__ float bf2f(bf16_t h) { return __uint_as_float(((unsigned)h) << 16); }
-__device__ __forceinline__ unsigned pk2(float lo, float hi) { return (unsigned)f2bf(lo) | ((unsigned)f2bf(hi) << 16); }
+typedef float f32x2_t __attribute__((ext_vector_type(2))); typedef __bf16 bf16x2_t __attribute__((ext_vector_type(2)));
+__device__ __forceinline__ unsigned pk2(float lo, float hi) { f32x2_t v = {lo, hi}; bf16x2_t b = __builtin_convertvector(v, bf16x2_t); return __builtin_bit_cast(unsigned, b); }
 __device__ __forceinline__ float silu_f(float v) { return v / (1.f + __expf(-v)); }
 __device__ __forceinline__ float wave_sum(float v) {
 #pragma unroll
@@ -278,10 +279,7 @@
         } else if (pn < 6) {
             epi_for_each(acc, u, wr, wc, fr, fq, [&](int row, int col, float* v) __attribute__((always_inline)) {
                 int b, t; if (ctx) { const int rc = row - MLAT; b = rc >> 8; t = rc & 255; } else { b = row >> 11; t = row & 2047; }
-                const int cc = col - 1024, hh = cc >> 7, dv = cc & 127, key = ctx ? t : CTX + t;
-                bf16_t* p = VT + ((size_t)((b * 4 + hh) * 128 + dv)) * KEYS + key;
-#pragma unroll
-                for (int e = 0; e < 8; ++e) p[(size_t)e * KEYS] = f2bf(v[e]);
+                store8_bf16(VT + (size_t)(b * KEYS + (ctx ? t : CTX + t)) * 512 + (col - 1024), v);
                 asm volatile("" ::: "memory"); });
         } else if (pn == 7 || pn == 8) {
             const float* lbp0 = lb + (pn == 7 ? 0 : 256) - (pn == 7 ? 1792 : 2048); float* G0 = (pn == 7 ? GF : GB) - (pn == 7 ? 1792 : 2048);
@@ -305,14 +303,18 @@
     }
 };
 
-constexpr int KS_STRIDE = 272, VS_STRIDE = 136;
-struct AttnArgs { const bf16_t* QA; const bf16_t* KC; const bf16_t* VT; float* STATS; bf16_t* MIX; const float* lamp; const float* subw; int nlat, nunits; };
-template <int PASS> __device__ __forceinline__ void attn_unit(unsigned char* lds, const AttnArgs& A, int unit) {
+
+constexpr int KS_STRIDE = 272, VS_STRIDE = 320;
+constexpr int ATT_KBUF = 64 * KS_STRIDE, ATT_VBUF = 64 * VS_STRIDE;
+constexpr int ATT_LDS = 2 * ATT_KBUF + 2 * ATT_VBUF;
+typedef short v4i16_t __attribute__((ext_vector_type(4)));
+struct AttnArgs { const bf16_t* QA; const bf16_t* KC; const bf16_t* VC; bf16_t* MIX; const float* lamp; const float* subw; int nlat, nunits; };
+__device__ __forceinline__ void attn_unit(unsigned char* lds, const AttnArgs& A, int unit) {
     const int tid = tid_opaque(), lane = tid & 63, wid = tid >> 6, r32 = lane & 31, hi = lane >> 5;
     int b, h, qrow0, nkeys;
     if (unit < A.nlat) { b = unit >> 5; h = (unit >> 3) & 3; qrow0 = b * SEQ + (unit & 7) * 256; nkeys = KEYS; }
     else { const int uc = unit - A.nlat; b = uc >> 2; h = uc & 3; qrow0 = MLAT + b * CTX; nkeys = CTX; }
-    unsigned char* Ks = lds; unsigned char* Vs = lds + 64 * KS_STRIDE;
+    const int nt = nkeys >> 6;
     const int qrow = qrow0 + wid * 32 + r32;
     bf16x8 qf[2][4];
     { const bf16_t* qp = A.QA + (size_t)qrow * 512 + h * 128 + hi * 8;
@@ -321,89 +323,109 @@
 #pragma unroll
           for (int s = 0; s < 4; ++s) qf[c][s] = *(const bf16x8*)(qp + c * 64 + s * 16); }
     const float lam = A.lamp[0];
-    float m0 = -1e30f, m1 = -1e30f, l0 = 0.f, l1 = 0.f, nM0 = 0.f, nM1 = 0.f;
-    f32x16 O[4];
-    if (PASS == 2) { nM0 = -A.STATS[(size_t)qrow * 8 + h * 2]; nM1 = -A.STATS[(size_t)qrow * 8 + h * 2 + 1];
-#pragma unroll
-        for (int d = 0; d < 4; ++d)
-#pragma unroll
-            for (int r = 0; r < 16; ++r) O[d][r] = 0.f; }
-    const bf16_t* kbase = A.KC + (size_t)b * KEYS * 512 + h * 128;
-    const bf16_t* vbase = A.VT + (size_t)((b * 4 + h) * 128) * KEYS;
-    for (int t0 = 0; t0 < nkeys; t0 += 64) {
-        __syncthreads();
-#pragma unroll
-        for (int i = 0; i < 2; ++i) { const int idx = tid + 512 * i, row = idx >> 4, ch = idx & 15;
-            *(u32x4*)(Ks + row * KS_STRIDE + ch * 16) = *(const u32x4*)(kbase + (size_t)(t0 + row) * 512 + ch * 8); }
-        if (PASS == 2) {
-#pragma unroll
-            for (int i = 0; i < 2; ++i) { const int idx = tid + 512 * i, row = idx >> 3, ch = idx & 7;
-                const u32x4 w = *(const u32x4*)(vbase + (size_t)row * KEYS + t0 + ch * 8);
-                u32x2 a, c2; a.x = w.x; a.y = w.y; c2.x = w.z; c2.y = w.w;
-                *(u32x2*)(Vs + row * VS_STRIDE + ch * 16) = a; *(u32x2*)(Vs + row * VS_STRIDE + ch * 16 + 8) = c2; }
-        }
-        __syncthreads();
+    const int srow = tid >> 4, sch = tid & 15;
+    const bf16_t* kg = A.KC + (size_t)(b * KEYS + srow) * 512 + h * 128 + sch * 8;
+    const bf16_t* vg = A.VC + (size_t)(b * KEYS + srow) * 512 + h * 128 + sch * 8;
+    const int kso = srow * KS_STRIDE + sch * 16, vso = srow * VS_STRIDE + sch * 16;
+    u32x4 kr0, kr1, vr0, vr1;
+#define ATT_GLOAD_K(t) do { kr0 = *(const u32x4*)(kg + (size_t)(t) * 64 * 512); kr1 = *(const u32x4*)(kg + (size_t)((t) * 64 + 32) * 512); } while (0)
+#define ATT_GLOAD_V(t) do { vr0 = *(const u32x4*)(vg + (size_t)(t) * 64 * 512); vr1 = *(const u32x4*)(vg + (size_t)((t) * 64 + 32) * 512); } while (0)
+#define ATT_LSTORE_K(buf) do { *(u32x4*)(lds + (buf) * ATT_KBUF + kso) = kr0; *(u32x4*)(lds + (buf) * ATT_KBUF + kso + 32 * KS_STRIDE) = kr1; } while (0)
+#define ATT_LSTORE_V(buf) do { *(u32x4*)(lds + 2 * ATT_KBUF + (buf) * ATT_VBUF + vso) = vr0; *(u32x4*)(lds + 2 * ATT_KBUF + (buf) * ATT_VBUF + vso + 32 * VS_STRIDE) = vr1; } while (0)
+    __syncthreads();
+    ATT_GLOAD_K(0); ATT_LSTORE_K(0);
+    __syncthreads();
+    float m0 = -1e30f, m1 = -1e30f, l0 = 0.f, l1 = 0.f;
+    for (int t = 0; t < nt; ++t) {
+        const int buf = t & 1;
+        if (t + 1 < nt) ATT_GLOAD_K(t + 1); else { ATT_GLOAD_K(0); ATT_GLOAD_V(0); }
 #pragma unroll
         for (int kb = 0; kb < 2; ++kb) {
             f32x16 S0, S1;
 #pragma unroll
-            for (int r = 0; r < 16; ++r) { S0[r] = nM0; S1[r] = nM1; }
-            const unsigned char* kp = Ks + (kb * 32 + r32) * KS_STRIDE + hi * 16;
+            for (int r = 0; r < 16; ++r) { S0[r] = 0.f; S1[r] = 0.f; }
+            const unsigned char* kp = lds + buf * ATT_KBUF + (kb * 32 + r32) * KS_STRIDE + hi * 16;
 #pragma unroll
             for (int s = 0; s < 4; ++s) {
                 const bf16x8 k0 = *(const bf16x8*)(kp + s * 32), k1 = *(const bf16x8*)(kp + 128 + s * 32);
                 S0 = __builtin_amdgcn_mfma_f32_32x32x16_bf16(k0, qf[0][s], S0, 0, 0, 0);
                 S1 = __builtin_amdgcn_mfma_f32_32x32x16_bf16(k1, qf[1][s], S1, 0, 0, 0);
             }
-            if (PASS == 1) {
-                float x0 = S0[0], x1 = S1[0];
-#pragma unroll
-                for (int r = 1; r < 16; ++r) { x0 = fmaxf(x0, S0[r]); x1 = fmaxf(x1, S1[r]); }
-                x0 = fmaxf(x0, __shfl_xor(x0, 32)); x1 = fmaxf(x1, __shfl_xor(x1, 32));
-                const float n0 = fmaxf(m0, x0), n1 = fmaxf(m1, x1);
-                float a0 = 0.f, a1 = 0.f;
-#pragma unroll
-                for (int r = 0; r < 16; ++r) { a0 += __builtin_amdgcn_exp2f(S0[r] - n0); a1 += __builtin_amdgcn_exp2f(S1[r] - n1); }
-                l0 = l0 * __builtin_amdgcn_exp2f(m0 - n0) + a0; l1 = l1 * __builtin_amdgcn_exp2f(m1 - n1) + a1; m0 = n0; m1 = n1;
-            } else {
-                bf16x8 pa[2];
-#pragma unroll
-                for (int sp = 0; sp < 2; ++sp) { float a[8];
-#pragma unroll
-                    for (int j = 0; j < 8; ++j) a[j] = __builtin_amdgcn_exp2f(S0[8 * sp + j]) - lam * __builtin_amdgcn_exp2f(S1[8 * sp + j]);
-                    u32x4 w; w.x = pk2(a[0], a[1]); w.y = pk2(a[2], a[3]); w.z = pk2(a[4], a[5]); w.w = pk2(a[6], a[7]);
-                    pa[sp] = __builtin_bit_cast(bf16x8, w); }
-#pragma unroll
-                for (int d = 0; d < 4; ++d)
-#pragma unroll
-                    for (int sp = 0; sp < 2; ++sp) {
-                        const unsigned char* vp = Vs + (d * 32 + r32) * VS_STRIDE + (kb * 32 + 16 * sp + 4 * hi) * 2;
-                        const s16x4 lo = *(const s16x4*)vp, hh = *(const s16x4*)(vp + 16);
-                        const bf16x8 vf = (bf16x8){lo[0], lo[1], lo[2], lo[3], hh[0], hh[1], hh[2], hh[3]};
-                        O[d] = __builtin_amdgcn_mfma_f32_32x32x16_bf16(vf, pa[sp], O[d], 0, 0, 0);
-                    }
+            float x0 = S0[0], x1 = S1[0];
+#pragma unroll
+            for (int r = 1; r < 16; ++r) { x0 = fmaxf(x0, S0[r]); x1 = fmaxf(x1, S1[r]); }
+            x0 = fmaxf(x0, __shfl_xor(x0, 32)); x1 = fmaxf(x1, __shfl_xor(x1, 32));
+            const float n0 = fmaxf(m0, x0), n1 = fmaxf(m1, x1);
+            float a0 = 0.f, a1 = 0.f;
+#pragma unroll
+            for (int r = 0; r < 16; ++r) { a0 += __builtin_amdgcn_exp2f(S0[r] - n0); a1 += __builtin_amdgcn_exp2f(S1[r] - n1); }
+            l0 = l0 * __builtin_amdgcn_exp2f(m0 - n0) + a0; l1 = l1 * __builtin_amdgcn_exp2f(m1 - n1) + a1; m0 = n0; m1 = n1;
+        }
+        ATT_LSTORE_K(buf ^ 1); if (t + 1 == nt) ATT_LSTORE_V(buf ^ 1);
+        __syncthreads();
+    }
+    l0 += __shfl_xor(l0, 32); l1 += __shfl_xor(l1, 32);
+    const float nM0 = -(m0 + __log2f(l0)), nM1 = -(m1 + __log2f(l1));
+    f32x16 O[4];
+#pragma unroll
+    for (int d = 0; d < 4; ++d)
+#pragma unroll
+        for (int r = 0; r < 16; ++r) O[d][r] = 0.f;
+    const int vlane = ((lane & 15) >> 2) * VS_STRIDE + (((lane >> 4) & 1) * 16 + (lane & 3) * 4) * 2 + 4 * hi * VS_STRIDE;
+    for (int t = 0; t < nt; ++t) {
+        const int buf = (nt + t) & 1;
+        if (t + 1 < nt) { ATT_GLOAD_K(t + 1); ATT_GLOAD_V(t + 1); }
+#pragma unroll
+        for (int kb = 0; kb < 2; ++kb) {
+            f32x16 S0, S1;
+#pragma unroll
+            for (int r = 0; r < 16; ++r) { S0[r] = nM0; S1[r] = nM1; }
+            const unsigned char* kp = lds + buf * ATT_KBUF + (kb * 32 + r32) * KS_STRIDE + hi * 16;
+#pragma unroll
+            for (int s = 0; s < 4; ++s) {
+                const bf16x8 k0 = *(const bf16x8*)(kp + s * 32), k1 = *(const bf16x8*)(kp + 128 + s * 32);
+                S0 = __builtin_amdgcn_mfma_f32_32x32x16_bf16(k0, qf[0][s], S0, 0, 0, 0);
+                S1 = __builtin_amdgcn_mfma_f32_32x32x16_bf16(k1, qf[1][s], S1, 0, 0, 0);
             }
+            bf16x8 pa[2];
+#pragma unroll
+            for (int sp = 0; sp < 2; ++sp) { float a[8];
+#pragma unroll
+                for (int j = 0; j < 8; ++j) a[j] = __builtin_amdgcn_exp2f(S0[8 * sp + j]) - lam * __builtin_amdgcn_exp2f(S1[8 * sp + j]);
+                u32x4 w; w.x = pk2(a[0], a[1]); w.y = pk2(a[2], a[3]); w.z = pk2(a[4], a[5]); w.w = pk2(a[6], a[7]);
+                pa[sp] = __builtin_bit_cast(bf16x8, w); }
+            const LAS unsigned char* vp = (const LAS unsigned char*)(lds + 2 * ATT_KBUF + buf * ATT_VBUF) + vlane + kb * 32 * VS_STRIDE;
+#pragma unroll
+            for (int d = 0; d < 4; ++d)
+#pragma unroll
+                for (int sp = 0; sp < 2; ++sp) {
+                    const v4i16_t lo = __builtin_amdgcn_ds_read_tr16_b64_v4i16((LAS v4i16_t*)(vp + (16 * sp) * VS_STRIDE + d * 64));
+                    const v4i16_t hh = __builtin_amdgcn_ds_read_tr16_b64_v4i16((LAS v4i16_t*)(vp + (16 * sp + 8) * VS_STRIDE + d * 64));
+                    const bf16x8 vf = (bf16x8){lo[0], lo[1], lo[2], lo[3], hh[0], hh[1], hh[2], hh[3]};
+                    O[d] = __builtin_amdgcn_mfma_f32_32x32x16_bf16(vf, pa[sp], O[d], 0, 0, 0);
+                }
         }
-    }
-    if (PASS == 1) {
-        l0 += __shfl_xor(l0, 32); l1 += __shfl_xor(l1, 32);
-        if (hi == 0) { A.STATS[(size_t)qrow * 8 + h * 2] = m0 + __log2f(l0); A.STATS[(size_t)qrow * 8 + h * 2 + 1] = m1 + __log2f(l1); }
-    } else {
-        float ss = 0.f;
-#pragma unroll
-        for (int d = 0; d < 4; ++d)
-#pragma unroll
-            for (int r = 0; r < 16; ++r) ss += O[d][r] * O[d][r];
-        ss += __shfl_xor(ss, 32);
-        const float sc = rsqrtf(ss * (1.f / 128.f) + EPS) * A.lamp[2];
-        bf16_t* op = A.MIX + (size_t)qrow * DM + h * 128;
-#pragma unroll
-        for (int d = 0; d < 4; ++d)
-#pragma unroll
-            for (int g = 0; g < 4; ++g) { const int dv = d * 32 + 8 * g + 4 * hi; const f32x4 w = *(const f32x4*)(A.subw + dv);
-                u32x2 pk; pk.x = pk2(O[d][4 * g] * sc * w[0], O[d][4 * g + 1] * sc * w[1]); pk.y = pk2(O[d][4 * g + 2] * sc * w[2], O[d][4 * g + 3] * sc * w[3]);
-                *(u32x2*)(op + dv) = pk; }
-    }
+        if (t + 1 < nt) { ATT_LSTORE_K(buf ^ 1); ATT_LSTORE_V(buf ^ 1); }
+        __syncthreads();
+    }
+#undef ATT_GLOAD_K
+#undef ATT_GLOAD_V
+#undef ATT_LSTORE_K
+#undef ATT_LSTORE_V
+    float ss = 0.f;
+#pragma unroll
+    for (int d = 0; d < 4; ++d)
+#pragma unroll
+        for (int r = 0; r < 16; ++r) ss += O[d][r] * O[d][r];
+    ss += __shfl_xor(ss, 32);
+    const float sc = rsqrtf(ss * (1.f / 128.f) + EPS) * A.lamp[2];
+    bf16_t* op = A.MIX + (size_t)qrow * DM + h * 128;
+#pragma unroll
+    for (int d = 0; d < 4; ++d)
+#pragma unroll
+        for (int g = 0; g < 4; ++g) { const int dv = d * 32 + 8 * g + 4 * hi; const f32x4 w = *(const f32x4*)(A.subw + dv);
+            u32x2 pk; pk.x = pk2(O[d][4 * g] * sc * w[0], O[d][4 * g + 1] * sc * w[1]); pk.y = pk2(O[d][4 * g + 2] * sc * w[2], O[d][4 * g + 3] * sc * w[3]);
+            *(u32x2*)(op + dv) = pk; }
 }
 
 struct P {
@@ -556,12 +578,19 @@
 __device__ __forceinline__ void ph_hgrn_h1(unsigned char* lds, const HgArgs& A, int nunits) {
     bf16_t* K2t = (bf16_t*)lds; bf16_t* Vt = K2t + 64 * LS; float (*part)[64] = (float (*)[64])(lds + 2 * 64 * LS * 2);
     const int tid = tid_opaque(), lane = tid & 63, wid = tid >> 6, d = tid & 63, p8 = tid >> 6;
-    for (int unit = blockIdx.x; unit < nunits; unit += gridDim.x) {
-        const int seq = unit / NCH, cs = unit % NCH, dir = seq & 1, bh = seq >> 1, b = bh >> 2, h = bh & 3;
-        const float* G = dir ? A.GB : A.GF; const float lbv = A.lb[dir * 256 + h * 64 + d];
-        float g[8], c[8]; int rows[8];
-#pragma unroll
-        for (int e = 0; e < 8; ++e) { rows[e] = hg_row(b, dir, cs, 8 * p8 + e); g[e] = log_forget(G[(size_t)rows[e] * 256 + h * 64 + d], lbv); }
+    float zc[8], zn[8]; bf16_t vc[8], vn[8];
+#define H1_LOAD(UNIT, Z, V) do { const int seq_ = (UNIT) / NCH, cs_ = (UNIT) % NCH, dir_ = seq_ & 1, bh_ = seq_ >> 1; const float* G_ = dir_ ? A.GB : A.GF; \
+        _Pragma("unroll") for (int e = 0; e < 8; ++e) { const size_t o_ = (size_t)hg_row(bh_ >> 2, dir_, cs_, 8 * p8 + e) * 256 + (bh_ & 3) * 64 + d; Z[e] = G_[o_]; V[e] = A.VH[o_]; } } while (0)
+    int unit = blockIdx.x;
+    if (unit < nunits) H1_LOAD(unit, zc, vc);
+    for (; unit < nunits; unit += gridDim.x) {
+        const int seq = unit / NCH, dir = seq & 1, h = (seq >> 1) & 3;
+        const bool more = unit + (int)gridDim.x < nunits;
+        if (more) H1_LOAD(unit + (int)gridDim.x, zn, vn);
+        const float lbv = A.lb[dir * 256 + h * 64 + d];
+        float g[8], c[8];
+#pragma unroll
+        for (int e = 0; e < 8; ++e) g[e] = log_forget(zc[e], lbv);
         c[0] = g[0];
 #pragma unroll
         for (int e = 1; e < 8; ++e) c[e] = c[e - 1] + g[e];
@@ -572,9 +601,9 @@
 #pragma unroll
         for (int q = 0; q < 8; ++q) { const float x = part[q][d]; tot += x; if (q < p8) off += x; }
 #pragma unroll
-        for (int e = 0; e < 8; ++e) { const float cc = c[e] + off; const float k = -expm1f(g[e]); K2t[d * LS + 8 * p8 + e] = f2bf(k * __expf(tot - cc)); }
-#pragma unroll
-        for (int e = 0; e < 8; ++e) Vt[d * LS + 8 * p8 + e] = A.VH[(size_t)rows[e] * 256 + h * 64 + d];
+        for (int e = 0; e < 8; ++e) { const float cc = c[e] + off; const float k = 1.f - __expf(g[e]); K2t[d * LS + 8 * p8 + e] = f2bf(k * __expf(tot - cc)); }
+#pragma unroll
+        for (int e = 0; e < 8; ++e) Vt[d * LS + 8 * p8 + e] = vc[e];
         if (p8 == 0) A.DC[(size_t)unit * 64 + d] = __expf(tot);
         __syncthreads();
         const int tm = wid >> 1; bf16_t* Lp = A.L + (size_t)unit * 4096;
@@ -583,7 +612,11 @@
             acc = mm_tile(Vt, K2t, tm, tn, lane, acc);
 #pragma unroll
             for (int r = 0; r < 4; ++r) Lp[(tm * 16 + 4 * (lane >> 4) + r) * 64 + tn * 16 + (lane & 15)] = f2bf(acc[r]); }
-    }
+        if (more) {
+#pragma unroll
+            for (int e = 0; e < 8; ++e) { zc[e] = zn[e]; vc[e] = vn[e]; } }
+    }
+#undef H1_LOAD
 }
 __device__ __forceinline__ void ph_hgrn_scan(bf16_t* L, const float* DC) {
     for (int idx = blockIdx.x * 512 + tid_opaque(); idx < 64 * 4096; idx += gridDim.x * 512) {
@@ -596,15 +629,23 @@
     bf16_t* Q1 = (bf16_t*)lds; bf16_t* K1 = Q1 + 64 * LS; bf16_t* Q2 = K1 + 64 * LS; bf16_t* Vt = Q2 + 64 * LS; bf16_t* St = Vt + 64 * LS; bf16_t* Sm = St + 64 * LS;
     float (*part)[64] = (float (*)[64])(lds + 6 * 64 * LS * 2); float (*Ol)[65] = (float (*)[65])(lds + 6 * 64 * LS * 2 + 8 * 64 * 4);
     const int tid = tid_opaque(), lane = tid & 63, wid = tid >> 6, d = tid & 63, p8 = tid >> 6;
-    for (int unit = blockIdx.x; unit < nunits; unit += gridDim.x) {
-        int b, h, J; bool ctx;
-        if (unit < nlat) { ctx = false; b = unit >> 7; h = (unit >> 5) & 3; J = unit & 31; } else { const int uc = unit - nlat; ctx = true; b = uc >> 4; h = (uc >> 2) & 3; J = uc & 3; }
+    float zc[8], zn[8]; bf16_t qc[8], qn[8], vc[8], vn[8], sc[8], sn[8];
+#define H3_DECODE(UNIT, DIR, B_, H_, J_, CTX_, CS_) do { if ((UNIT) < nlat) { CTX_ = false; B_ = (UNIT) >> 7; H_ = ((UNIT) >> 5) & 3; J_ = (UNIT) & 31; } else { const int uc_ = (UNIT) - nlat; CTX_ = true; B_ = uc_ >> 4; H_ = (uc_ >> 2) & 3; J_ = uc_ & 3; } \
+        CS_ = CTX_ ? ((DIR) ? 3 - J_ : J_) : ((DIR) ? 4 + 31 - J_ : 4 + J_); } while (0)
+#define H3_LOAD(UNIT, DIR, Z, Q, V, S) do { int b_, h_, j_, cs_; bool cx_; H3_DECODE(UNIT, DIR, b_, h_, j_, cx_, cs_); const float* G_ = (DIR) ? A.GB : A.GF; \
+        const bf16_t* Sp_ = A.L + ((size_t)((b_ * 4 + h_) * 2 + (DIR)) * NCH + cs_) * 4096; \
+        _Pragma("unroll") for (int e = 0; e < 8; ++e) { const size_t o_ = (size_t)hg_row(b_, (DIR), cs_, 8 * p8 + e) * 256 + h_ * 64 + d; Z[e] = G_[o_]; Q[e] = A.QH[o_]; V[e] = A.VH[o_]; S[e] = Sp_[(8 * p8 + e) * 64 + d]; } } while (0)
+    int unit = blockIdx.x;
+    if (unit < nunits) H3_LOAD(unit, 0, zc, qc, vc, sc);
+    for (; unit < nunits; unit += gridDim.x) {
+        int b, h, J, cs0; bool ctx; H3_DECODE(unit, 0, b, h, J, ctx, cs0); (void)cs0;
         for (int dir = 0; dir < 2; ++dir) {
-            const int cs = ctx ? (dir ? 3 - J : J) : (dir ? 4 + 31 - J : 4 + J);
-            const int seq = (b * 4 + h) * 2 + dir; const float* G = dir ? A.GB : A.GF; const float lbv = A.lb[dir * 256 + h * 64 + d];
-            float g[8], c[8]; int rows[8];
-#pragma unroll
-            for (int e = 0; e < 8; ++e) { rows[e] = hg_row(b, dir, cs, 8 * p8 + e); g[e] = log_forget(G[(size_t)rows[e] * 256 + h * 64 + d], lbv); }
+            const int nu = dir == 0 ? unit : unit + (int)gridDim.x, nd = dir ^ 1; const bool more = nu < nunits;
+            if (more) H3_LOAD(nu, nd, zn, qn, vn, sn);
+            const float lbv = A.lb[dir * 256 + h * 64 + d];
+            float g[8], c[8];
+#pragma unroll
+            for (int e = 0; e < 8; ++e) g[e] = log_forget(zc[e], lbv);
             c[0] = g[0];
 #pragma unroll
             for (int e = 1; e < 8; ++e) c[e] = c[e - 1] + g[e];
@@ -614,19 +655,18 @@
             float off = 0.f, R = 0.f;
 #pragma unroll
             for (int q = 0; q < 8; ++q) { const float x = part[q][d]; if (q < 4) R += x; if (q < p8) off += x; }
-            const bf16_t* Sp = A.L + ((size_t)seq * NCH + cs) * 4096;
-#pragma unroll
-            for (int e = 0; e < 8; ++e) { const int i = 8 * p8 + e; const float cc = c[e] + off, k = -expm1f(g[e]), q = bf2f(A.QH[(size_t)rows[e] * 256 + h * 64 + d]);
+#pragma unroll
+            for (int e = 0; e < 8; ++e) { const int i = 8 * p8 + e; const float cc = c[e] + off, k = 1.f - __expf(g[e]), q = bf2f(qc[e]);
                 Q1[i * LS + d] = f2bf(q * __expf(cc - R)); K1[i * LS + d] = f2bf(k * __expf(R - cc)); Q2[i * LS + d] = f2bf(q * __expf(cc));
-                Vt[d * LS + i] = A.VH[(size_t)rows[e] * 256 + h * 64 + d];
-                St[i * LS + d] = Sp[i * 64 + d]; }
+                Vt[d * LS + i] = vc[e];
+                St[i * LS + d] = sc[e]; }
             __syncthreads();
             const int tm = wid >> 1, q4 = lane >> 4, r16 = lane & 15;
 #pragma unroll
             for (int j = 0; j < 2; ++j) { const int tn = 2 * (wid & 1) + j; f32x4 acc = {0.f, 0.f, 0.f, 0.f};
                 acc = mm_tile(Q1, K1, tm, tn, lane, acc);
 #pragma unroll
-                for (int r = 0; r < 4; ++r) { const int t = tm * 16 + 4 * q4 + r, s = tn * 16 + r16; Sm[t * LS + s] = f2bf(s <= t ? acc[r] : 0.f); } }
+                for (int r = 0; r < 4; ++r) { const int t = tm * 16 + 4 * q4 + r, sidx = tn * 16 + r16; Sm[t * LS + sidx] = f2bf(sidx <= t ? acc[r] : 0.f); } }
             __syncthreads();
 #pragma unroll
             for (int j = 0; j < 2; ++j) { const int tn = 2 * (wid & 1) + j; f32x4 acc = {0.f, 0.f, 0.f, 0.f};
@@ -636,6 +676,9 @@
                 for (int r = 0; r < 4; ++r) { const int t = tm * 16 + 4 * q4 + r, v = tn * 16 + r16;
                     if (dir == 0) Ol[t][v] = acc[r]; else Ol[63 - t][v] += acc[r]; } }
             __syncthreads();
+            if (more) {
+#pragma unroll
+                for (int e = 0; e < 8; ++e) { zc[e] = zn[e]; qc[e] = qn[e]; vc[e] = vn[e]; sc[e] = sn[e]; } }
         }
         {
             const int tk = tid >> 3, v0 = (tid & 7) * 8; const int row = ctx ? MLAT + b * CTX + J * 64 + tk : b * SEQ + J * 64 + tk;
@@ -651,28 +694,47 @@
             store8_bf16(A.MIX + (size_t)row * DM + 512 + h * 64 + v0, o);
         }
     }
-}
-
+#undef H3_LOAD
+#undef H3_DECODE
+}
+
+constexpr int FS = 264;
+constexpr int PREP_T = 32 * FS * 2;
+__device__ __forceinline__ void dftprep_tables(unsigned char* lds) {
+    bf16_t* Tc = (bf16_t*)(lds + PREP_T); bf16_t* Ts = Tc + 64 * LS;
+    __syncthreads();
+    for (int i = tid_opaque(); i < 4096; i += 512) { const int c = i >> 6, cp = i & 63, ph = (c * cp) & 63; float sn, cs; sincospif((float)ph / 32.f, &sn, &cs); Tc[c * LS + cp] = f2bf(cs * 0.125f); Ts[c * LS + cp] = f2bf(sn * 0.125f); }
+    __syncthreads();
+}
 __device__ __forceinline__ void dftprep_unit(unsigned char* lds, const bf16_t* UU, int rowbase, int L, bf16_t* Bt, int unit) {
-    float (*F)[256] = (float (*)[256])lds; float (*T)[64] = (float (*)[64])(lds + 32 * 256 * 4);
-    const int tid = tid_opaque(), ntile = L / 32, b = unit / ntile, k0 = (unit % ntile) * 32, hL = L / 2;
-    __syncthreads();
-    if (tid < 64) { float s, c; sincospif((float)tid / 32.f, &s, &c); T[0][tid] = c * 0.125f; T[1][tid] = s * 0.125f; }
-    for (int i = tid; i < 32 * 256; i += 512) { const int r = i >> 8, ch = i & 255, kk = k0 + r; const int k = kk <= hL ? kk : kk - hL;
-        const float a = bf2f(UU[(size_t)(rowbase + b * L + k) * 256 + ch]);
-        float f;
-        if (k == 0 || k == hL) f = a; else { const float bb = bf2f(UU[(size_t)(rowbase + b * L + L - k) * 256 + ch]); f = kk <= hL ? a + bb : a - bb; }
-        F[r][ch] = f; }
-    __syncthreads();
-    const int ch = tid >> 1, half = tid & 1, g = ch >> 6, cp = ch & 63;
-    float o[16];
-#pragma unroll
-    for (int i = 0; i < 16; ++i) o[i] = 0.f;
-    for (int c = 0; c < 64; ++c) { const int ph = (c * cp) & 63; const float tc = T[0][ph], ts = T[1][ph];
-#pragma unroll
-        for (int i = 0; i < 16; ++i) { const int r = 16 * half + i; o[i] += F[r][g * 64 + c] * ((k0 + r) <= hL ? tc : ts); } }
-    bf16_t* op = Bt + (size_t)(b * 256 + ch) * L + k0 + 16 * half;
-    store8_bf16(op, o); store8_bf16(op + 8, o + 8);
+    bf16_t* F = (bf16_t*)lds; const bf16_t* Tc = (const bf16_t*)(lds + PREP_T); const bf16_t* Ts = Tc + 64 * LS;
+    const int tid = tid_opaque(), lane = tid & 63, wid = tid >> 6, ntile = L / 32, b = unit / ntile, k0 = (unit % ntile) * 32, hL = L / 2;
+    __syncthreads();
+#pragma unroll
+    for (int pass = 0; pass < 2; ++pass) { const int r = (tid >> 5) + 16 * pass, c8 = (tid & 31) * 8, kk = k0 + r, k = kk <= hL ? kk : kk - hL;
+        const u32x4 a = *(const u32x4*)(UU + (size_t)(rowbase + b * L + k) * 256 + c8);
+        u32x4 o = a;
+        if (k != 0 && k != hL) { const u32x4 bb = *(const u32x4*)(UU + (size_t)(rowbase + b * L + L - k) * 256 + c8); const float sg = kk <= hL ? 1.f : -1.f;
+            const unsigned aw[4] = {a.x, a.y, a.z, a.w}, bw[4] = {bb.x, bb.y, bb.z, bb.w}; unsigned ow[4];
+#pragma unroll
+            for (int e = 0; e < 4; ++e) ow[e] = pk2(__uint_as_float(aw[e] << 16) + sg * __uint_as_float(bw[e] << 16), __uint_as_float(aw[e] & 0xffff0000u) + sg * __uint_as_float(bw[e] & 0xffff0000u));
+            o.x = ow[0]; o.y = ow[1]; o.z = ow[2]; o.w = ow[3]; }
+        *(u32x4*)(F + r * FS + c8) = o; }
+    __syncthreads();
+    const int g = wid >> 1, half = wid & 1, r16 = lane & 15, q4 = lane >> 4;
+    bf16x8 af[2];
+#pragma unroll
+    for (int ks = 0; ks < 2; ++ks) af[ks] = *(const bf16x8*)(F + (half * 16 + r16) * FS + g * 64 + ks * 32 + q4 * 8);
+#pragma unroll
+    for (int nt = 0; nt < 4; ++nt) { f32x4 dc = {0.f, 0.f, 0.f, 0.f}, ds = {0.f, 0.f, 0.f, 0.f};
+#pragma unroll
+        for (int ks = 0; ks < 2; ++ks) { const bf16x8 bc = *(const bf16x8*)(Tc + (nt * 16 + r16) * LS + ks * 32 + q4 * 8), bs = *(const bf16x8*)(Ts + (nt * 16 + r16) * LS + ks * 32 + q4 * 8);
+            dc = __builtin_amdgcn_mfma_f32_16x16x32_bf16(af[ks], bc, dc, 0, 0, 0); ds = __builtin_amdgcn_mfma_f32_16x16x32_bf16(af[ks], bs, ds, 0, 0, 0); }
+        const int kr = k0 + half * 16 + 4 * q4; float o[4];
+#pragma unroll
+        for (int e = 0; e < 4; ++e) o[e] = (kr + e) <= hL ? dc[e] : ds[e];
+        u32x2 pk; pk.x = pk2(o[0], o[1]); pk.y = pk2(o[2], o[3]);
+        *(u32x2*)(Bt + (size_t)(b * 256 + g * 64 + nt * 16 + r16) * L + kr) = pk; }
 }
 
 __device__ __forceinline__ void ph_convgate(const bf16_t* U, int nrows, int seqlen, const float* conv_w, const float* conv_b, bf16_t* G, int grow0) {
@@ -882,15 +944,14 @@
         xcd_barrier(bar);
         { pg8::Gemm g{H, WIN + (size_t)li * PW * DM, MTOT, PW, DM, 0}; EpiInProj E{QA, KC, VT, QH, VH, OG, UU, GF, GB, ROPE, LB + li * 512}; for (int rep = 0; rep < REP_INPROJ; ++rep) ph_gemm(lds, g, E); }
         xcd_barrier(bar);
-        const AttnArgs AA{QA, KC, VT, STATS, MIX, LAM + li, p.subln_w + li * 128, 256, last ? 256 : 288};
+        const AttnArgs AA{QA, KC, VT, MIX, LAM + li, p.subln_w + li * 128, 256, last ? 256 : 288};
         const HgArgs HA{QH, VH, OG, GF, GB, LBUF, DC, MIX, p.hgrn_norm_w + li * 64, LB + li * 512};
-        for (int rep = 0; rep < REP_A1; ++rep) for (int u = bid; u < AA.nunits; u += G) attn_unit<1>(lds, AA, u);
-        __syncthreads();
         for (int rep = 0; rep < REP_H1; ++rep) ph_hgrn_h1(lds, HA, 64 * NCH);
+        dftprep_tables(lds);
         for (int rep = 0; rep < REP_PREP; ++rep) for (int u = bid; u < NB * SEQ / 32; u += G) dftprep_unit(lds, UU, 0, SEQ, BT, u);
         if (!last) for (int u = bid; u < NB * CTX / 32; u += G) dftprep_unit(lds, UU, MLAT, CTX, BTC, u);
         xcd_barrier(bar);
-        for (int rep = 0; rep < REP_A2; ++rep) for (int u = bid; u < AA.nunits; u += G) attn_unit<2>(lds, AA, u);
+        for (int rep = 0; rep < REP_A2; ++rep) for (int u = bid; u < AA.nunits; u += G) attn_unit(lds, AA, u);
         ph_hgrn_scan(LBUF, DC);
         __syncthreads();
         { pg8::Gemm g{DFT, BT, SEQ, NB * 256, SEQ, 0}; EpiDft E{MIX, 0, SEQ}; for (int rep = 0; rep < REP_DFT; ++rep) ph_gemm(lds, g, E); }
```

Result: faster. 2.393 ms (-11.9%).
